# Performance work log

Hardware: AMD Instinct MI355X
Metric: run time of the kernel (lower is better)

Reference implementation:

```python
"""Two-layer hybrid diffusion / flow-matching backbone over latent tokens with an un-noised context prefix.

Layer i uses token mixer (i mod 2): 0 = multi-head latent attention (low-rank compressed KV,
decoupled 2-D axial rotary key), 1 = bidirectional order-2 Hyena long convolution. Every layer is
followed by an expert-choice routed SwiGLU mixture of experts. Pre-RMSNorm with adaLN shift/scale/gate
from SiLU(c) (latent tokens) or SiLU(c_ctx) (context tokens), plain gated residual adds, final RMSNorm.

Inputs:  x (BATCH, SEQ, D_MODEL), c (BATCH, D_MODEL), ctx (BATCH, CTX_LEN, D_MODEL), c_ctx (D_MODEL,),
         plus per-layer parameters.
Output:  latent stream (BATCH, SEQ, D_MODEL).
"""
import math
import jax, jax.numpy as jnp
from jax import lax

D_MODEL = 2048
BATCH = 2
SEQ = 4096
DEPTH = 2

GRID_W = 64
CTX_LEN = 256
N_MIXERS = 2
N_MLA_LAYERS = (DEPTH + N_MIXERS - 1) // N_MIXERS
N_HYENA_LAYERS = DEPTH // N_MIXERS
NORM_EPS = 1e-6
MLA_HEADS = 16
MLA_Q_RANK = 512
MLA_KV_RANK = 256
MLA_NOPE_DIM = 128
MLA_ROPE_DIM = 64
MLA_V_DIM = 128
MLA_IN_DIM = MLA_Q_RANK + MLA_KV_RANK + MLA_ROPE_DIM
ROPE_THETA = 10000.0
Q_BLOCK = 128
HYENA_ORDER = 2
HYENA_SHORT = 3
HYENA_BANDS = 16
HYENA_EMB = 1 + 2 * HYENA_BANDS
HYENA_FILTER_WIDTH = 64
HYENA_TARGET = 1e-2
HYENA_FAST_PCT = 0.3
HYENA_SLOW_PCT = 1.5
N_EXPERTS = 16
EC_CAPACITY_FACTOR = 2
EXPERT_FF = 1024


F32 = jnp.float32


def rmsnorm(x, g):
    x32 = x.astype(F32)
    y = x32 * lax.rsqrt(jnp.mean(x32 * x32, axis=-1, keepdims=True) + NORM_EPS)
    return (y * g.astype(F32)).astype(x.dtype)


def ada_modulation(cvec, w, b):
    m = jax.nn.silu(cvec) @ w + b
    return m.reshape(cvec.shape[0], 6, D_MODEL)


def modulate(h, shift, scale):
    return h * (1 + scale[:, None, :]) + shift[:, None, :]


def axial_rope_tables(rows):
    row = jnp.broadcast_to(jnp.arange(rows)[:, None], (rows, GRID_W)).reshape(-1).astype(F32)
    col = jnp.broadcast_to(jnp.arange(GRID_W)[None, :], (rows, GRID_W)).reshape(-1).astype(F32)
    n_freq = MLA_ROPE_DIM // 4
    inv = ROPE_THETA ** (-jnp.arange(n_freq, dtype=F32) / n_freq)
    ang = jnp.concatenate([row[:, None] * inv, col[:, None] * inv], axis=-1)
    return jnp.cos(ang), jnp.sin(ang)


def apply_rope(x, cos, sin):
    half = MLA_ROPE_DIM // 2
    x32 = x.astype(F32)
    x1, x2 = x32[..., :half], x32[..., half:]
    out = jnp.concatenate([x1 * cos - x2 * sin, x2 * cos + x1 * sin], axis=-1)
    return out.astype(x.dtype)


def mla_latents(h, w_in, g_q, g_kv, w_uq, w_ukv, with_queries):
    B, L, _ = h.shape
    if with_queries:
        proj = h @ w_in
        cq, rest = proj[..., :MLA_Q_RANK], proj[..., MLA_Q_RANK:]
    else:
        rest = h @ w_in[:, MLA_Q_RANK:]
    ckv, k_rope = rest[..., :MLA_KV_RANK], rest[..., MLA_KV_RANK:]
    kv = (rmsnorm(ckv, g_kv) @ w_ukv).reshape(B, L, MLA_HEADS, MLA_NOPE_DIM + MLA_V_DIM)
    k_nope, v = kv[..., :MLA_NOPE_DIM], kv[..., MLA_NOPE_DIM:]
    if with_queries:
        q = (rmsnorm(cq, g_q) @ w_uq).reshape(B, L, MLA_HEADS, MLA_NOPE_DIM + MLA_ROPE_DIM)
        return k_nope, k_rope, v, q[..., :MLA_NOPE_DIM], q[..., MLA_NOPE_DIM:]
    return k_nope, k_rope, v


def block_attention(q_nope, q_rope, k_nope, k_rope, v):
    B, L = q_nope.shape[:2]
    nb = L // Q_BLOCK
    scale = (MLA_NOPE_DIM + MLA_ROPE_DIM) ** -0.5

    def split(t):
        return jnp.moveaxis(t.reshape((B, nb, Q_BLOCK) + t.shape[2:]), 1, 0)

    def one_block(args):
        qn, qr = args
        s = jnp.einsum('bqhd,bkhd->bhqk', qn, k_nope) + jnp.einsum('bqhr,bkr->bhqk', qr, k_rope)
        p = jax.nn.softmax(s.astype(F32) * scale, axis=-1).astype(v.dtype)
        return jnp.einsum('bhqk,bkhd->bqhd', p, v)

    o = lax.map(one_block, (split(q_nope), split(q_rope)))
    return jnp.moveaxis(o, 0, 1).reshape(B, L, MLA_HEADS * MLA_V_DIM)


def mla_mixer(h, h_c, rows, ctx_out, w_in, g_q, g_kv, w_uq, w_ukv, w_o):
    cos, sin = axial_rope_tables(rows)
    kn, kr, v, qn, qr = mla_latents(h, w_in, g_q, g_kv, w_uq, w_ukv, True)
    qr = apply_rope(qr, cos[:, None, :], sin[:, None, :])
    kr = apply_rope(kr, cos, sin)
    ctx_side = mla_latents(h_c, w_in, g_q, g_kv, w_uq, w_ukv, ctx_out)
    kn_c, kr_c, v_c = ctx_side[0], ctx_side[1], ctx_side[2]
    o = block_attention(qn, qr,
                        jnp.concatenate([kn, kn_c], axis=1),
                        jnp.concatenate([kr, kr_c], axis=1),
                        jnp.concatenate([v, v_c], axis=1))
    y = o @ w_o
    y_c = None
    if ctx_out:
        y_c = block_attention(ctx_side[3], ctx_side[4], kn_c, kr_c, v_c) @ w_o
    return y, y_c


def hyena_filters(L, w1, b1, w2, b2, w3, b3, freq):
    t = jnp.arange(L, dtype=F32) / L
    w = 2 * math.pi * jnp.arange(L, dtype=F32) / L
    bands = jnp.linspace(1e-4, HYENA_BANDS - 1, HYENA_BANDS, dtype=F32)
    ang = w[:, None] * bands[None, :]
    z = jnp.concatenate([t[:, None], jnp.cos(ang), -jnp.sin(ang)], axis=-1)
    fr = freq.astype(F32)
    a = jnp.sin(fr * (z @ w1.astype(F32) + b1.astype(F32)))
    a = jnp.sin(fr * (a @ w2.astype(F32) + b2.astype(F32)))
    hf = (a @ w3.astype(F32) + b3.astype(F32)).reshape(L, HYENA_ORDER, 2, D_MODEL)
    max_decay = math.log(HYENA_TARGET) / HYENA_FAST_PCT
    min_decay = math.log(HYENA_TARGET) / HYENA_SLOW_PCT
    deltas = jnp.linspace(min_decay, max_decay, D_MODEL, dtype=F32)
    hf = hf * jnp.exp(-t[:, None] * jnp.abs(deltas))[:, None, None, :]
    fwd = hf[:, :, 0]
    bwd = hf[1:, :, 1][::-1]
    k2 = jnp.concatenate([fwd, jnp.zeros((1, HYENA_ORDER, D_MODEL), F32), bwd], axis=0)
    k2 = k2 * lax.rsqrt(jnp.sum(k2 * k2, axis=0, keepdims=True) + NORM_EPS)
    return jnp.fft.rfft(k2, axis=0)


def short_conv(u, w, b):
    L = u.shape[1]
    up = jnp.pad(u, ((0, 0), (1, 1), (0, 0)))
    return up[:, :L] * w[0] + up[:, 1:L + 1] * w[1] + up[:, 2:] * w[2] + b


def long_conv(z, kf, skip):
    L = z.shape[1]
    z32 = z.astype(F32)
    zf = jnp.fft.rfft(z32, n=2 * L, axis=1)
    y = jnp.fft.irfft(zf * kf[None], n=2 * L, axis=1)[:, :L]
    return (y + skip.astype(F32) * z32).astype(z.dtype)


def hyena_mixer(h, w_in, conv_w, conv_b, f_w1, f_b1, f_w2, f_b2, f_w3, f_b3, f_freq, skip, w_out):
    L = h.shape[1]
    u = short_conv(h @ w_in, conv_w, conv_b)
    v, x1, x2 = u[..., :D_MODEL], u[..., D_MODEL:2 * D_MODEL], u[..., 2 * D_MODEL:]
    kf = hyena_filters(L, f_w1, f_b1, f_w2, f_b2, f_w3, f_b3, f_freq)
    z = x1 * long_conv(v, kf[:, 0], skip[0])
    z = x2 * long_conv(z, kf[:, 1], skip[1])
    return z @ w_out


def expert_choice_ffn(h, w_router, w_gate, w_up, w_down):
    B, T, D = h.shape
    cap = EC_CAPACITY_FACTOR * T // N_EXPERTS
    aff = jax.nn.softmax((h @ w_router).astype(F32), axis=-1)
    g, idx = lax.top_k(jnp.swapaxes(aff, 1, 2), cap)
    xg = jax.vmap(lambda hb, ib: hb[ib])(h, idx)
    a = jnp.einsum('becd,edf->becf', xg, w_gate)
    u = jnp.einsum('becd,edf->becf', xg, w_up)
    y = jnp.einsum('becf,efd->becd', jax.nn.silu(a) * u, w_down) * g[..., None].astype(h.dtype)
    return jax.vmap(lambda ib, yb: jnp.zeros((T, D), h.dtype).at[ib.reshape(-1)].add(yb.reshape(-1, D)))(idx, y)


def setup_inputs(seed: int = 0) -> dict:
    key = jax.random.key(seed)
    ks = jax.random.split(key, 32)
    D, E, F = D_MODEL, N_EXPERTS, EXPERT_FF
    nm, nh = N_MLA_LAYERS, N_HYENA_LAYERS

    def nrm(k, shape, scale):
        return jax.random.normal(k, shape, F32) * scale

    return {
        'x': nrm(ks[0], (BATCH, SEQ, D), 1.0),
        'c': nrm(ks[1], (BATCH, D), 1.0),
        'ctx': nrm(ks[2], (BATCH, CTX_LEN, D), 1.0),
        'c_ctx': nrm(ks[3], (D,), 1.0),
        'ada_w': nrm(ks[4], (DEPTH, D, 6 * D), 0.5 * D ** -0.5),
        'ada_b': nrm(ks[5], (DEPTH, 6 * D), 0.01),
        'norm_g': 1.0 + nrm(ks[6], (DEPTH, 2, D), 0.01),
        'final_g': 1.0 + nrm(ks[7], (D,), 0.01),
        'mla_w_in': nrm(ks[8], (nm, D, MLA_IN_DIM), D ** -0.5),
        'mla_g_q': 1.0 + nrm(ks[9], (nm, MLA_Q_RANK), 0.01),
        'mla_g_kv': 1.0 + nrm(ks[10], (nm, MLA_KV_RANK), 0.01),
        'mla_w_uq': nrm(ks[11], (nm, MLA_Q_RANK, MLA_HEADS * (MLA_NOPE_DIM + MLA_ROPE_DIM)), MLA_Q_RANK ** -0.5),
        'mla_w_ukv': nrm(ks[12], (nm, MLA_KV_RANK, MLA_HEADS * (MLA_NOPE_DIM + MLA_V_DIM)), MLA_KV_RANK ** -0.5),
        'mla_w_o': nrm(ks[13], (nm, MLA_HEADS * MLA_V_DIM, D), (MLA_HEADS * MLA_V_DIM) ** -0.5),
        'hy_w_in': nrm(ks[14], (nh, D, 3 * D), D ** -0.5),
        'hy_conv_w': nrm(ks[15], (nh, HYENA_SHORT, 3 * D), 0.6),
        'hy_conv_b': nrm(ks[16], (nh, 3 * D), 0.01),
        'hy_f_w1': nrm(ks[17], (nh, HYENA_EMB, HYENA_FILTER_WIDTH), HYENA_EMB ** -0.5),
        'hy_f_b1': nrm(ks[18], (nh, HYENA_FILTER_WIDTH), 0.1),
        'hy_f_w2': nrm(ks[19], (nh, HYENA_FILTER_WIDTH, HYENA_FILTER_WIDTH), HYENA_FILTER_WIDTH ** -0.5),
        'hy_f_b2': nrm(ks[20], (nh, HYENA_FILTER_WIDTH), 0.1),
        'hy_f_w3': nrm(ks[21], (nh, HYENA_FILTER_WIDTH, HYENA_ORDER * 2 * D), HYENA_FILTER_WIDTH ** -0.5),
        'hy_f_b3': nrm(ks[22], (nh, HYENA_ORDER * 2 * D), 0.01),
        'hy_f_freq': 1.0 + nrm(ks[23], (nh, HYENA_FILTER_WIDTH), 0.1),
        'hy_skip': nrm(ks[24], (nh, HYENA_ORDER, D), 0.5),
        'hy_w_out': nrm(ks[25], (nh, D, D), D ** -0.5),
        'moe_w_router': nrm(ks[26], (DEPTH, D, E), D ** -0.5),
        'moe_w_gate': nrm(ks[27], (DEPTH, E, D, F), D ** -0.5),
        'moe_w_up': nrm(ks[28], (DEPTH, E, D, F), D ** -0.5),
        'moe_w_down': nrm(ks[29], (DEPTH, E, F, D), F ** -0.5),
    }


def reference(x, c, ctx, c_ctx, ada_w, ada_b, norm_g, final_g,
              mla_w_in, mla_g_q, mla_g_kv, mla_w_uq, mla_w_ukv, mla_w_o,
              hy_w_in, hy_conv_w, hy_conv_b, hy_f_w1, hy_f_b1, hy_f_w2, hy_f_b2,
              hy_f_w3, hy_f_b3, hy_f_freq, hy_skip, hy_w_out,
              moe_w_router, moe_w_gate, moe_w_up, moe_w_down):
    ROWS = x.shape[1] // GRID_W
    for i in range(DEPTH):
        kind = i % N_MIXERS
        m = i // N_MIXERS
        ctx_out = any(j % N_MIXERS == 0 for j in range(i + 1, DEPTH))
        ctx_in = ctx_out or kind == 0
        mod = ada_modulation(c, ada_w[i], ada_b[i])
        h = modulate(rmsnorm(x, norm_g[i, 0]), mod[:, 0], mod[:, 1])
        h_c, mod_c = None, None
        if ctx_in:
            mod_c = ada_modulation(c_ctx[None], ada_w[i], ada_b[i])
            h_c = modulate(rmsnorm(ctx, norm_g[i, 0]), mod_c[:, 0], mod_c[:, 1])
        if kind == 0:
            y, y_c = mla_mixer(h, h_c, ROWS, ctx_out, mla_w_in[m], mla_g_q[m], mla_g_kv[m],
                               mla_w_uq[m], mla_w_ukv[m], mla_w_o[m])
        else:
            hp = (hy_w_in[m], hy_conv_w[m], hy_conv_b[m], hy_f_w1[m], hy_f_b1[m], hy_f_w2[m],
                  hy_f_b2[m], hy_f_w3[m], hy_f_b3[m], hy_f_freq[m], hy_skip[m], hy_w_out[m])
            y = hyena_mixer(h, *hp)
            y_c = hyena_mixer(h_c, *hp) if ctx_out else None
        x = x + mod[:, 2][:, None, :] * y
        hm = modulate(rmsnorm(x, norm_g[i, 1]), mod[:, 3], mod[:, 4])
        x = x + mod[:, 5][:, None, :] * expert_choice_ffn(hm, moe_w_router[i], moe_w_gate[i],
                                                          moe_w_up[i], moe_w_down[i])
        if ctx_out:
            ctx = ctx + mod_c[:, 2][:, None, :] * y_c
            hmc = modulate(rmsnorm(ctx, norm_g[i, 1]), mod_c[:, 3], mod_c[:, 4])
            ctx = ctx + mod_c[:, 5][:, None, :] * expert_choice_ffn(hmc, moe_w_router[i], moe_w_gate[i],
                                                                    moe_w_up[i], moe_w_down[i])
    return rmsnorm(x, final_g)
```

## Files before the change

### kernel.hip

```cpp
#include <hip/hip_runtime.h>
#include <cstdio>
#include <cstdint>
namespace pg8 {
#define PG8_LAS __attribute__((address_space(3)))
typedef unsigned short bf16_t;
typedef short bf16x8 __attribute__((ext_vector_type(8)));
typedef float f32x4 __attribute__((ext_vector_type(4)));
typedef unsigned u32x4 __attribute__((ext_vector_type(4)));
constexpr int BM = 256, BK = 64, HALF = 128, HTB = HALF * BK * 2  , STAGE_BYTES = 8 * HTB, NXCD = 8, WGM = 8;

__host__ __device__ __forceinline__ int lds_byte(int r, int c) { const int st = (r >> 4) * 2 + (c >> 5), rr = r & 15, cc = c & 31, ob = rr * 64 + cc * 2; return st * 1024 + (ob ^ (((ob >> 9) & 1) << 5)); }
__host__ __device__ __forceinline__ void stage_rc(int b, int& R, int& C) { const int st = b / 1024, sb = b % 1024, swz = sb ^ (((sb >> 9) & 1) << 5); R = (st >> 1) * 16 + swz / 64; C = (st & 1) * 32 + (swz % 64) / 2; }
__host__ __device__ __forceinline__ int perm32(int rho) { const int n = rho >> 4, i = rho & 15; return 8 * (i >> 2) + 4 * n + (i & 3); }

struct Unit { int pm, pn; };
struct Gemm { const bf16_t* A; const bf16_t* Bt; int M, N, K; };

struct StaticOrder {
    int nM, nN, nwg, G, c;
    __host__ __device__ void init(int M, int N, int G_, int c_) { nM = M / BM; nN = N / BM; nwg = nM * nN; G = G_; c = c_; }
    __host__ __device__ bool next(int i, Unit& u) const {
        const long L = (long)i * G + c; if (L >= nwg) return false;
        int wgid = (int)L; { const int q = nwg / NXCD, r = nwg % NXCD, xcd = wgid % NXCD, off = wgid / NXCD; wgid = (xcd < r ? xcd * (q + 1) : r * (q + 1) + (xcd - r) * q) + off; }
        const int nig = WGM * nN, gid = wgid / nig, fm = gid * WGM, gsz = (nM - fm) < WGM ? (nM - fm) : WGM;
        u.pm = fm + ((wgid % nig) % gsz); u.pn = (wgid % nig) / gsz; return true;
    }
    __device__ __forceinline__ void a_ready(const Unit&) const {}
    __device__ __forceinline__ void done(const Unit&) const {}
};

__device__ __forceinline__ unsigned cvt_pk_bf16(float lo, float hi) { unsigned r; asm volatile("v_cvt_pk_bf16_f32 %0, %1, %2" : "=v"(r) : "v"(lo), "v"(hi)); return r; }
typedef float f32x2 __attribute__((ext_vector_type(2)));
struct EpiF32Plain {
    static constexpr bool PERM = false, AFTER_DRAIN = false;
    float* C; int ldc; int pn_mask;
    __device__ __forceinline__ void operator()(const f32x4 (&acc)[2][2][4][2], const Unit& u, int wr, int wc, int fr, int fq) const {
        const int row0 = u.pm * BM + wr * 64 + fr, col0 = (u.pn & pn_mask) * BM + wc * 32 + 4 * fq;
#pragma unroll
        for (int ai = 0; ai < 2; ++ai)
#pragma unroll
            for (int m = 0; m < 4; ++m) { float* rowp = C + (size_t)(row0 + ai * HALF + m * 16) * ldc + col0;
#pragma unroll
                for (int bj = 0; bj < 2; ++bj)
#pragma unroll
                    for (int n = 0; n < 2; ++n) *(f32x4*)(rowp + bj * HALF + n * 16) = acc[ai][bj][m][n]; }
    }
};
struct EpiBf16Plain {
    static constexpr bool PERM = true, AFTER_DRAIN = false;
    bf16_t* O; int ldc; int pn_mask;
    __device__ __forceinline__ void operator()(const f32x4 (&acc)[2][2][4][2], const Unit& u, int wr, int wc, int fr, int fq) const {
        const int row0 = u.pm * BM + wr * 64 + fr, col0 = (u.pn & pn_mask) * BM + wc * 32 + 8 * fq;
#pragma unroll
        for (int ai = 0; ai < 2; ++ai)
#pragma unroll
            for (int m = 0; m < 4; ++m) { bf16_t* rowp = O + (size_t)(row0 + ai * HALF + m * 16) * ldc + col0;
#pragma unroll
                for (int bj = 0; bj < 2; ++bj) { const f32x4 v0 = acc[ai][bj][m][0], v1 = acc[ai][bj][m][1];
                    u32x4 w; w.x = cvt_pk_bf16(v0[0], v0[1]); w.y = cvt_pk_bf16(v0[2], v0[3]); w.z = cvt_pk_bf16(v1[0], v1[1]); w.w = cvt_pk_bf16(v1[2], v1[3]);
                    *(u32x4*)(rowp + bj * HALF) = w; } }
    }
};
struct EpiQRope {
    static constexpr bool PERM = true, AFTER_DRAIN = false;
    bf16_t* O; const float* cs;
    __device__ __forceinline__ void operator()(const f32x4 (&acc)[2][2][4][2], const Unit& u, int wr, int wc, int fr, int fq) const {
        const int row0 = u.pm * BM + wr * 64 + fr;
#pragma unroll
        for (int ai = 0; ai < 2; ++ai)
#pragma unroll
            for (int m = 0; m < 4; ++m) { const int row = row0 + ai * HALF + m * 16; const int bb = row >= 4352 ? 1 : 0; const int l = row - bb * 4352; const bool lat = l < 4096; const int lp = lat ? l : 0;
#pragma unroll
                for (int bj = 0; bj < 2; ++bj) { const int c0 = u.pn * BM + bj * HALF + wc * 32 + 8 * fq; const int hh = c0 / 192, jj = c0 - hh * 192;
                    f32x4 v0 = acc[ai][bj][m][0], v1 = acc[ai][bj][m][1];
                    if (jj >= 128 && lat) { const f32x4* cp = (const f32x4*)(cs + ((size_t)lp * 32 + ((jj - 128) >> 1)) * 2); const f32x4 ca = cp[0], cb = cp[1];
                        const f32x4 a = v0, b = v1;
                        v0[0] = a[0] * ca[0] - a[1] * ca[1]; v0[1] = a[1] * ca[0] + a[0] * ca[1]; v0[2] = a[2] * ca[2] - a[3] * ca[3]; v0[3] = a[3] * ca[2] + a[2] * ca[3];
                        v1[0] = b[0] * cb[0] - b[1] * cb[1]; v1[1] = b[1] * cb[0] + b[0] * cb[1]; v1[2] = b[2] * cb[2] - b[3] * cb[3]; v1[3] = b[3] * cb[2] + b[2] * cb[3]; }
                    u32x4 w; w.x = cvt_pk_bf16(v0[0], v0[1]); w.y = cvt_pk_bf16(v0[2], v0[3]); w.z = cvt_pk_bf16(v1[0], v1[1]); w.w = cvt_pk_bf16(v1[2], v1[3]);
                    *(u32x4*)(O + (size_t)row * 3072 + c0) = w; } }
    }
};
struct EpiResid {
    static constexpr bool PERM = false, AFTER_DRAIN = false;
    const float* base; float* out; const float* gate; int gstride;
    __device__ __forceinline__ void operator()(const f32x4 (&acc)[2][2][4][2], const Unit& u, int wr, int wc, int fr, int fq) const {
        const int row0 = u.pm * BM + wr * 64 + fr, col0 = u.pn * BM + wc * 32 + 4 * fq; const float* gp = gate + (size_t)(u.pm >> 4) * gstride + col0;
        f32x4 gv[2][2];
#pragma unroll
        for (int bj = 0; bj < 2; ++bj)
#pragma unroll
            for (int n = 0; n < 2; ++n) gv[bj][n] = *(const f32x4*)(gp + bj * HALF + n * 16);
#pragma unroll
        for (int ai = 0; ai < 2; ++ai)
#pragma unroll
            for (int m = 0; m < 4; ++m) { const size_t off = (size_t)(row0 + ai * HALF + m * 16) * 2048 + col0;
#pragma unroll
                for (int bj = 0; bj < 2; ++bj)
#pragma unroll
                    for (int n = 0; n < 2; ++n) { const f32x4 bs = *(const f32x4*)(base + off + bj * HALF + n * 16); *(f32x4*)(out + off + bj * HALF + n * 16) = bs + gv[bj][n] * acc[ai][bj][m][n]; }
                asm volatile("" ::: "memory"); }
    }
};
struct EpiSwiGLU {
    static constexpr bool PERM = true, AFTER_DRAIN = false;
    bf16_t* O;
    __device__ __forceinline__ float silu(float g) const { return g * __builtin_amdgcn_rcpf(1.0f + __builtin_amdgcn_exp2f(-1.4426950408889634f * g)); }
    __device__ __forceinline__ void operator()(const f32x4 (&acc)[2][2][4][2], const Unit& u, int wr, int wc, int fr, int fq) const {
        const int row0 = u.pm * BM + wr * 64 + fr, col0 = (u.pn & 7) * 128 + wc * 32 + 8 * fq;
#pragma unroll
        for (int ai = 0; ai < 2; ++ai)
#pragma unroll
            for (int m = 0; m < 4; ++m) { const f32x4 g0 = acc[ai][0][m][0], g1 = acc[ai][0][m][1], u0 = acc[ai][1][m][0], u1 = acc[ai][1][m][1];
                u32x4 w; w.x = cvt_pk_bf16(silu(g0[0]) * u0[0], silu(g0[1]) * u0[1]); w.y = cvt_pk_bf16(silu(g0[2]) * u0[2], silu(g0[3]) * u0[3]);
                w.z = cvt_pk_bf16(silu(g1[0]) * u1[0], silu(g1[1]) * u1[1]); w.w = cvt_pk_bf16(silu(g1[2]) * u1[2], silu(g1[3]) * u1[3]);
                *(u32x4*)(O + (size_t)(row0 + ai * HALF + m * 16) * 1024 + col0) = w; }
    }
};
struct HfOrder {
    int G, c, skip;
    __device__ __forceinline__ bool next(int i, Unit& u) const {
        int L;
        if (G > skip + 8) { if (c < skip) return false; L = (c - skip) + i * (G - skip); } else L = i * G + c;
        if (L >= 512) return false;
        const int dir = L >> 8, w = L & 255; u.pm = dir * 16 + (w & 15); u.pn = dir * 16 + (w >> 4); return true;
    }
    __device__ __forceinline__ void a_ready(const Unit&) const {}
    __device__ __forceinline__ void done(const Unit&) const {}
};
struct MoeOrder {
    int G, c;
    __device__ __forceinline__ bool next(int i, Unit& u) const {
        int e, j;
        if (G == 256) { if (i >= 2) return false; e = i * 8 + (c & 7); j = c >> 3; }
        else { const int L = i * G + c; if (L >= 512) return false; e = L >> 5; j = L & 31; }
        u.pm = e * 4 + (j & 3); u.pn = e * 8 + (j >> 2); return true;
    }
    __device__ __forceinline__ void a_ready(const Unit&) const {}
    __device__ __forceinline__ void done(const Unit&) const {}
};

template <class Epi, class Sched, bool ALIGN_EPI = false, bool SP2 = false>
__device__ __forceinline__ void gemm_phase(PG8_LAS unsigned char* lds, const Gemm g, const Sched& S, const Epi& E) {
    const int tid = threadIdx.x, wid = __builtin_amdgcn_readfirstlane(tid >> 6), lane = tid & 63, wr = wid >> 2, wc = wid & 3, fr = lane & 15, fq = lane >> 4;
    const int K = g.K, nt = K / BK;
    unsigned voffA[2], voffB[2];
#pragma unroll
    for (int i = 0; i < 2; ++i) { int R, C; stage_rc(tid * 16 + i * 8192, R, C); const int Rb = Epi::PERM ? ((R & ~31) + perm32(R & 31)) : R;
        voffA[i] = (unsigned)(R * K + C) * 2u; voffB[i] = (unsigned)(Rb * K + C) * 2u; }
    const size_t kstep = (size_t)(BK * 2);
    const size_t hstep = (size_t)HALF * K * 2;
    const size_t tstep = 2 * hstep;
    const unsigned ldsw = (unsigned)wid * 1024u;
    const int aoff = lds_byte(wr * 64 + fr, fq * 8), boff = lds_byte(wc * 32 + fr, fq * 8);
#define PG8_SA(b, h) (((b) * 2 + (h)) * HTB)
#define PG8_SB(b, h) ((4 + (b) * 2 + (h)) * HTB)
#define PG8_STAGE(bufoff, gbase, voff) do { _Pragma("unroll") for (int _i = 0; _i < 2; ++_i) \
        __builtin_amdgcn_global_load_lds((const unsigned*)((const char*)(gbase) + (voff)[_i]), (PG8_LAS unsigned*)(lds + (bufoff) + ldsw + _i * 8192), 16, 0, 0); } while (0)
#define PG8_LDA(dst, b, h) do { _Pragma("unroll") for (int m = 0; m < 4; ++m) _Pragma("unroll") for (int k = 0; k < 2; ++k) dst[m][k] = *(const PG8_LAS bf16x8*)(lds + PG8_SA(b, h) + aoff + m * 2048 + k * 1024); } while (0)
#define PG8_LDB(dst, b, h) do { _Pragma("unroll") for (int n = 0; n < 2; ++n) _Pragma("unroll") for (int k = 0; k < 2; ++k) dst[n][k] = *(const PG8_LAS bf16x8*)(lds + PG8_SB(b, h) + boff + n * 2048 + k * 1024); } while (0)
#define PG8_MMA(ai, bj, At, Bt) do { __builtin_amdgcn_s_setprio(1); _Pragma("unroll") for (int m = 0; m < 4; ++m) _Pragma("unroll") for (int n = 0; n < 2; ++n) _Pragma("unroll") for (int k = 0; k < 2; ++k) \
        acc[ai][bj][m][n] = __builtin_amdgcn_mfma_f32_16x16x32_bf16(Bt[n][k], At[m][k], acc[ai][bj][m][n], 0, 0, 0); __builtin_amdgcn_s_setprio(0); } while (0)
#define PG8_WAIT_V(n) asm volatile("s_waitcnt vmcnt(" #n ")" ::: "memory")
#define PG8_WAIT_L(n) asm volatile("s_waitcnt lgkmcnt(" #n ")" ::: "memory")
#define PG8_BAR __builtin_amdgcn_s_barrier()
#define PG8_SCHED __builtin_amdgcn_sched_barrier(0)
    Unit cur, nxt; int ui = 0;
    if (!S.next(0, cur)) return;
    f32x4 acc[2][2][4][2];
#pragma unroll
    for (int a = 0; a < 2; ++a)
#pragma unroll
        for (int b = 0; b < 2; ++b)
#pragma unroll
            for (int m = 0; m < 4; ++m)
#pragma unroll
                for (int n = 0; n < 2; ++n) acc[a][b][m][n] = (f32x4){0.f, 0.f, 0.f, 0.f};
    bf16x8 At[4][2], B0[2][2], B1[2][2];
    const char* cA = (const char*)g.A + (size_t)cur.pm * tstep; const char* cB = (const char*)g.Bt + (size_t)cur.pn * tstep;
    S.a_ready(cur);
    if constexpr (SP2) {
        PG8_STAGE(PG8_SB(0, 0), cB, voffB); PG8_STAGE(PG8_SB(0, 1), cB + hstep, voffB); PG8_STAGE(PG8_SA(0, 0), cA, voffA); PG8_STAGE(PG8_SA(0, 1), cA + hstep, voffA);
        if (wr == 1) PG8_BAR;
        PG8_WAIT_V(2); PG8_BAR;
        PG8_STAGE(PG8_SB(1, 0), cB + kstep, voffB); PG8_STAGE(PG8_SA(1, 0), cA + kstep, voffA); PG8_STAGE(PG8_SB(1, 1), cB + hstep + kstep, voffB);
        PG8_WAIT_V(6); PG8_BAR;
    } else {
        PG8_STAGE(PG8_SB(0, 0), cB, voffB); PG8_STAGE(PG8_SA(0, 0), cA, voffA); PG8_STAGE(PG8_SB(0, 1), cB + hstep, voffB); PG8_STAGE(PG8_SA(0, 1), cA + hstep, voffA);
        if (wr == 1) PG8_BAR;
        PG8_WAIT_V(4); PG8_BAR;
        PG8_STAGE(PG8_SB(1, 0), cB + kstep, voffB); PG8_STAGE(PG8_SA(1, 0), cA + kstep, voffA); PG8_STAGE(PG8_SB(1, 1), cB + hstep + kstep, voffB);
        PG8_WAIT_V(6); PG8_BAR;
    }
    for (;;) {
        const bool has_next = S.next(ui + 1, nxt);
        const char* nA = has_next ? (const char*)g.A + (size_t)nxt.pm * tstep : cA; const char* nB = has_next ? (const char*)g.Bt + (size_t)nxt.pn * tstep : cB;
        for (int t = 0; t < nt; t += 2) {
            const bool last = (t == nt - 2);
            const char* a1 = cA + (size_t)(t + 1) * kstep;
            const char* a2 = last ? nA : cA + (size_t)(t + 2) * kstep; const char* b2 = last ? nB : cB + (size_t)(t + 2) * kstep;
            const char* a3 = a2 + kstep; const char* b3 = b2 + kstep;
            if (last && has_next) S.a_ready(nxt);
            if constexpr (SP2) {
            PG8_LDB(B0, 0, 0); PG8_LDB(B1, 0, 1); PG8_SCHED; PG8_LDA(At, 0, 0); PG8_STAGE(PG8_SA(1, 1), a1 + hstep, voffA);
            PG8_WAIT_V(8); PG8_WAIT_L(0); PG8_BAR; PG8_MMA(0, 0, At, B0); PG8_MMA(0, 1, At, B1); PG8_BAR; PG8_SCHED;
            PG8_LDA(At, 0, 1); PG8_STAGE(PG8_SB(0, 0), b2, voffB); PG8_STAGE(PG8_SB(0, 1), b2 + hstep, voffB); PG8_STAGE(PG8_SA(0, 0), a2, voffA);
            PG8_WAIT_V(8); PG8_WAIT_L(0); PG8_BAR; PG8_MMA(1, 0, At, B0); PG8_MMA(1, 1, At, B1); PG8_BAR; PG8_SCHED;
            PG8_LDB(B0, 1, 0); PG8_LDB(B1, 1, 1); PG8_SCHED; PG8_LDA(At, 1, 0); PG8_STAGE(PG8_SA(0, 1), a2 + hstep, voffA);
            PG8_WAIT_V(8); PG8_WAIT_L(0); PG8_BAR; PG8_MMA(0, 0, At, B0); PG8_MMA(0, 1, At, B1); PG8_BAR; PG8_SCHED;
            PG8_LDA(At, 1, 1); PG8_STAGE(PG8_SB(1, 0), b3, voffB); PG8_STAGE(PG8_SB(1, 1), b3 + hstep, voffB); PG8_STAGE(PG8_SA(1, 0), a3, voffA);
            PG8_WAIT_V(8); PG8_WAIT_L(0); PG8_BAR; PG8_MMA(1, 0, At, B0); PG8_MMA(1, 1, At, B1); PG8_BAR; PG8_SCHED;
            } else {
            PG8_LDB(B0, 0, 0); PG8_SCHED; PG8_LDA(At, 0, 0); PG8_STAGE(PG8_SA(1, 1), a1 + hstep, voffA);
            PG8_WAIT_L(8); PG8_BAR; PG8_WAIT_L(0); PG8_MMA(0, 0, At, B0); PG8_BAR; PG8_SCHED;
            PG8_LDB(B1, 0, 1); PG8_STAGE(PG8_SB(0, 0), b2, voffB);
            PG8_BAR; PG8_WAIT_L(0); PG8_MMA(0, 1, At, B1); PG8_BAR;
            PG8_LDA(At, 0, 1); PG8_STAGE(PG8_SA(0, 0), a2, voffA);
            PG8_BAR; PG8_WAIT_L(0); PG8_MMA(1, 0, At, B0); PG8_BAR; PG8_SCHED;
            PG8_STAGE(PG8_SB(0, 1), b2 + hstep, voffB);
            PG8_WAIT_V(6); PG8_BAR; PG8_MMA(1, 1, At, B1); PG8_BAR;
            PG8_LDB(B0, 1, 0); PG8_SCHED; PG8_LDA(At, 1, 0); PG8_STAGE(PG8_SA(0, 1), a2 + hstep, voffA);
            PG8_WAIT_L(8); PG8_BAR; PG8_WAIT_L(0); PG8_MMA(0, 0, At, B0); PG8_BAR; PG8_SCHED;
            PG8_LDB(B1, 1, 1); PG8_STAGE(PG8_SB(1, 0), b3, voffB);
            PG8_BAR; PG8_WAIT_L(0); PG8_MMA(0, 1, At, B1); PG8_BAR;
            PG8_LDA(At, 1, 1); PG8_STAGE(PG8_SA(1, 0), a3, voffA);
            PG8_BAR; PG8_WAIT_L(0); PG8_MMA(1, 0, At, B0); PG8_BAR; PG8_SCHED;
            PG8_STAGE(PG8_SB(1, 1), b3 + hstep, voffB);
            PG8_WAIT_V(6); PG8_BAR; PG8_MMA(1, 1, At, B1); PG8_BAR;
            }
        }
        if constexpr (ALIGN_EPI) { if (wr == 0) PG8_BAR; }
        if constexpr (!Epi::AFTER_DRAIN) { E(acc, cur, wr, wc, fr, fq); S.done(cur); }
        if (!has_next) break;
#pragma unroll
        for (int a = 0; a < 2; ++a)
#pragma unroll
            for (int b = 0; b < 2; ++b)
#pragma unroll
                for (int m = 0; m < 4; ++m)
#pragma unroll
                    for (int n = 0; n < 2; ++n) acc[a][b][m][n] = (f32x4){0.f, 0.f, 0.f, 0.f};
        cur = nxt; cA = nA; cB = nB; ++ui;
        if constexpr (ALIGN_EPI) { if (wr == 1) PG8_BAR; }
    }
    PG8_WAIT_V(0);
    if constexpr (!ALIGN_EPI) { if (wr == 0) PG8_BAR; }
    PG8_BAR;
    if constexpr (Epi::AFTER_DRAIN) { E.fused(acc, cur, wr, wc, fr, fq, lds, wid, lane); S.done(cur); }
#undef PG8_SA
#undef PG8_SB
#undef PG8_STAGE
#undef PG8_LDA
#undef PG8_LDB
#undef PG8_MMA
#undef PG8_WAIT_V
#undef PG8_WAIT_L
#undef PG8_BAR
#undef PG8_SCHED
}
}
#define GAS __attribute__((address_space(1)))
#define LAS __attribute__((address_space(3)))
typedef unsigned short bf16;
typedef unsigned v4u __attribute__((ext_vector_type(4)));
typedef unsigned v2u __attribute__((ext_vector_type(2)));
typedef float f32x4 __attribute__((ext_vector_type(4)));
typedef float f32x2 __attribute__((ext_vector_type(2)));
typedef float f32x16 __attribute__((ext_vector_type(16)));
typedef short bf16x8 __attribute__((ext_vector_type(8)));
typedef short s16x4 __attribute__((ext_vector_type(4)));
typedef GAS unsigned gu32;
#define RLX_AGENT __ATOMIC_RELAXED, __HIP_MEMORY_SCOPE_AGENT
#define LDS_WAIT() asm volatile("s_waitcnt lgkmcnt(0)" ::: "memory")
#define VM_WAIT() asm volatile("s_waitcnt vmcnt(0)" ::: "memory")
__device__ __forceinline__ unsigned pk2(float lo, float hi) { unsigned r; asm volatile("v_cvt_pk_bf16_f32 %0, %1, %2" : "=v"(r) : "v"(lo), "v"(hi)); return r; }
__device__ __forceinline__ float bf_lo(unsigned w) { return __uint_as_float(w << 16); }
__device__ __forceinline__ float bf_hi(unsigned w) { return __uint_as_float(w & 0xffff0000u); }
__device__ __forceinline__ float bf1(bf16 h) { return __uint_as_float(((unsigned)h) << 16); }
__device__ __forceinline__ int opq(int x) { asm volatile("" : "+v"(x)); return x; }
__device__ __forceinline__ float wave_sum(float v) {
#pragma unroll
    for (int o = 1; o < 64; o <<= 1) v += __shfl_xor(v, o);
    return v;
}
__device__ __forceinline__ int wave_sum_i(int v) {
#pragma unroll
    for (int o = 1; o < 64; o <<= 1) v += __shfl_xor(v, o);
    return v;
}

#define XB_TMO      128
#define XB_XCNT(j)  (256  + 64 * (j))
#define XB_XSUB(j)  (1280 + 64 * (j))
#define XB_XGEN(j)  (2304 + 64 * (j))
#define XB_TOP      3328
#define XB_TOPGEN   3392
#define XCD_BAR_WORDS 3456
#define XB_SPIN_CAP (1u << 18)

__device__ __forceinline__ unsigned xb_ld(unsigned* p)              { return __hip_atomic_load(p, __ATOMIC_RELAXED, __HIP_MEMORY_SCOPE_AGENT); }
__device__ __forceinline__ unsigned xb_add(unsigned* p, unsigned v) { return __hip_atomic_fetch_add(p, v, __ATOMIC_RELAXED, __HIP_MEMORY_SCOPE_AGENT); }
__device__ __forceinline__ unsigned xb_xcc_id() { return (unsigned)__builtin_amdgcn_s_getreg((3 << 11) | 20) & 0xFu; }
#define XB_SPIN(cond, bar) do { unsigned _sp = 0; while (cond) { __builtin_amdgcn_s_sleep(1); \
    if ((++_sp & 255u) == 0u) { if (xb_ld(&(bar)[XB_TMO])) break; if (_sp > XB_SPIN_CAP) { atomicAdd(&(bar)[XB_TMO], 1u); break; } } } } while (0)

struct XcdBarrier {
    unsigned* bar; unsigned x;
    volatile LAS unsigned* st;
};

__device__ __forceinline__ XcdBarrier xcd_barrier_post(unsigned* bar, volatile LAS unsigned* st) {
    XcdBarrier b; b.bar = bar; b.x = xb_xcc_id(); b.st = st;
    if (threadIdx.x == 0) (void)xb_add(&bar[XB_XCNT(b.x)], 1u);
    return b;
}
__device__ __forceinline__ void xcd_barrier_complete(unsigned* bar, unsigned x, unsigned& nloc, unsigned& nx) {
    const unsigned G = gridDim.x * gridDim.y * gridDim.z;
    unsigned sum, cnt, mine, sp = 0u;
    for (;;) {
        sum = 0u; cnt = 0u; mine = 0u;
#pragma unroll
        for (unsigned j = 0; j < 16; ++j) { const unsigned c = xb_ld(&bar[XB_XCNT(j)]); sum += c; cnt += (c > 0u) ? 1u : 0u; mine = (j == x) ? c : mine; }
        if (sum == G) break;
        __builtin_amdgcn_s_sleep(1);
        if ((++sp & 255u) == 0u) { if (xb_ld(&bar[XB_TMO])) break; if (sp > XB_SPIN_CAP) { atomicAdd(&bar[XB_TMO], 1u); break; } }
    }
    nloc = mine > 0u ? mine : 1u; nx = cnt > 0u ? cnt : 1u;
}

__device__ __forceinline__ void xcd_barrier(const XcdBarrier& b) {
    asm volatile("s_waitcnt vmcnt(0)" ::: "memory");
    __syncthreads();
    if (threadIdx.x == 0) {
        unsigned* bar = b.bar;
        __builtin_amdgcn_s_waitcnt(0);
        unsigned nloc = b.st[0], nx = b.st[1];
        if (nloc == 0u) { xcd_barrier_complete(bar, b.x, nloc, nx); b.st[0] = nloc; b.st[1] = nx; }
        const unsigned old = xb_add(&bar[XB_XSUB(b.x)], 1u);
        const unsigned gen = old / nloc;
        if (old + 1u == (gen + 1u) * nloc) {
            __builtin_amdgcn_fence(__ATOMIC_RELEASE, "agent");
            asm volatile("s_waitcnt vmcnt(0)" ::: "memory");
            const unsigned og = xb_add(&bar[XB_TOP], 1u);
            const unsigned tg = og / nx;
            if (og + 1u == (tg + 1u) * nx) xb_add(&bar[XB_TOPGEN], 1u);
            else XB_SPIN(xb_ld(&bar[XB_TOPGEN]) == tg, bar);
            __builtin_amdgcn_fence(__ATOMIC_ACQUIRE, "agent");
            xb_add(&bar[XB_XGEN(b.x)], 1u);
            asm volatile("s_waitcnt vmcnt(0)" ::: "memory");
        } else {
            XB_SPIN(xb_ld(&bar[XB_XGEN(b.x)]) == gen, bar);
            __builtin_amdgcn_fence(__ATOMIC_ACQUIRE, "agent");
            asm volatile("s_waitcnt vmcnt(0)" ::: "memory");
        }
    }
    __syncthreads();
}

constexpr int NWAVES = 8;
constexpr int DM = 2048, NB = 2, SEQ = 4096, CTXL = 256, LT = SEQ + CTXL  , MT = NB * LT  , MX = NB * SEQ  ;
constexpr int NH = 16, QRANK = 512, KVRANK = 256, INDIM = 832, INPAD = 1024, QW = NH * 192  , KVW = NH * 256  ;
constexpr int NE = 16, CAP = 512, FFD = 1024, MROWS = NB * NE * CAP  ;
constexpr float EPS = 1e-6f;
constexpr size_t MiB = 1u << 20;
constexpr size_t WS_CTL = 0, CTL_ZERO_BYTES = 1 * MiB;
constexpr size_t WS_MOD = 64 * 1024;
constexpr size_t WS_CS = 1 * MiB, WS_A2S = 2 * MiB  , WS_A2RS = 4 * MiB  , WS_W3S = 58 * MiB  , WS_TW = 6 * MiB  , WS_AFF = 7 * MiB  , WS_TOK = 7 * MiB + 512 * 1024  ;
constexpr size_t WS_WIN = 8 * MiB, WS_WUQ = 12 * MiB, WS_WUKV = 15 * MiB, WS_WO = 17 * MiB, WS_HYWOUT = 25 * MiB, WS_HYWIN = 33 * MiB;
constexpr size_t WS_WGU = 64 * MiB  , WS_WD = 320 * MiB  ;
constexpr size_t WS_H = 448 * MiB  , WS_PROJ = 482 * MiB  , WS_CQN = 516 * MiB, WS_CKVN = 525 * MiB, WS_KROPE = 530 * MiB;
constexpr size_t WS_Q = 532 * MiB, WS_KV = 583 * MiB, WS_O = 651 * MiB, WS_X1 = 683 * MiB  , WS_XG = 747 * MiB, WS_ACT = 811 * MiB, WS_Y = 843 * MiB, WS_HF = 907 * MiB  , WS_END = 1035 * MiB;
constexpr size_t WS_U = 532 * MiB  , WS_ZT = 628 * MiB  , WS_Z = 482 * MiB  ;
constexpr int CW_TMO = 0, CW_BAR = 4096;
constexpr int LDS_BYTES = 155648, MISC_OFF = 153600;
constexpr int NPHASE = 21;

struct Frame {
    LAS unsigned char* lds; unsigned char* ldsg;
    int tid, wave, vcu, G;
    float* out; unsigned char* ws;
};
__device__ __forceinline__ const float* arg_in(int i) {
    const __attribute__((address_space(4))) unsigned long long* ka = (const __attribute__((address_space(4))) unsigned long long*)__builtin_amdgcn_kernarg_segment_ptr();
    asm volatile("" : "+s"(ka));
    return (const float*)(const __attribute__((address_space(1))) float*)ka[i];
}
#define WSP(T, off) ((T*)(F.ws + (off)))

__device__ __forceinline__ int uq_srccol(int n) { const int hh = n / 192, jj = n - hh * 192; if (jj < 128) return n; const int r = jj - 128; return hh * 192 + 128 + (r >> 1) + 32 * (r & 1); }
template <bool VEC>
__device__ __forceinline__ void transpose_item(const float* src, int N, int c0, int k0, bf16* dst, int K, LAS float* scr, int lane) {
    if constexpr (VEC) {
        const float* s = src + (size_t)k0 * N + c0 + (lane & 15) * 4;
        f32x4 v[16];
#pragma unroll
        for (int i = 0; i < 16; ++i) v[i] = __builtin_nontemporal_load((const f32x4*)(s + (size_t)(4 * i + (lane >> 4)) * N));
#pragma unroll
        for (int i = 0; i < 16; ++i) { LAS float* d = scr + (4 * i + (lane >> 4)) * 65 + (lane & 15) * 4; d[0] = v[i][0]; d[1] = v[i][1]; d[2] = v[i][2]; d[3] = v[i][3]; }
    } else {
        const int sc = uq_srccol(c0 + lane);
        const float* s = src + (size_t)k0 * N + sc;
#pragma unroll 16
        for (int kk = 0; kk < 64; ++kk) scr[kk * 65 + lane] = s[(size_t)kk * N];
    }
    LDS_WAIT(); asm volatile("" ::: "memory");
    const int c = lane & 7;
#pragma unroll
    for (int jj = 0; jj < 8; ++jj) { const int n = (lane >> 3) + 8 * jj; const LAS float* s = scr + (8 * c) * 65 + n;
        v4u o; o.x = pk2(s[0 * 65], s[1 * 65]); o.y = pk2(s[2 * 65], s[3 * 65]); o.z = pk2(s[4 * 65], s[5 * 65]); o.w = pk2(s[6 * 65], s[7 * 65]);
        *(v4u*)(dst + (size_t)n * K + k0 + 8 * c) = o; }
    LDS_WAIT(); asm volatile("" ::: "memory");
}
__device__ __forceinline__ float silu_f(float x) { return x / (1.0f + __expf(-x)); }

constexpr int CI0 = 32 * 13, CI1 = 8 * 48, CI2 = 4 * 64, CI_EARLY = CI0 + CI1 + CI2;
constexpr int CI3 = 32 * 32, CI4 = 32 * 32, CI5 = 32 * 96, CI_GU = 32 * 1024, CI_D = 32 * 512, CI_LATE = CI3 + CI4 + CI5 + CI_GU + CI_D;
__device__ __forceinline__ void convert_early(Frame& F) {
    const int lane = opq(F.tid) & 63;
    const int gw = F.vcu * NWAVES + F.wave, NGW = F.G * NWAVES;
    LAS float* scr = (LAS float*)(F.lds + F.wave * 16640);
#pragma unroll 1
    for (int it = gw; it < CI_EARLY; it += NGW) {
        int r = it; const float* src; int N, c0, k0, K; bf16* dst; bool vec = true;
        if (r < CI0) { const int kb = r / 13, nb = r % 13; src = arg_in(8); N = INDIM; c0 = nb * 64; k0 = kb * 64; K = DM; dst = WSP(bf16, WS_WIN) + (size_t)nb * 64 * DM; }
        else if ((r -= CI0) < CI1) { const int kb = r / 48, nb = r % 48; src = arg_in(11); N = QW; c0 = nb * 64; k0 = kb * 64; K = QRANK; dst = WSP(bf16, WS_WUQ) + (size_t)nb * 64 * QRANK; vec = false; }
        else { r -= CI1; const int kb = r / 64, nb = r % 64; src = arg_in(12); N = KVW; c0 = nb * 64; k0 = kb * 64; K = KVRANK; dst = WSP(bf16, WS_WUKV) + (size_t)nb * 64 * KVRANK; }
        if (vec) transpose_item<true>(src, N, c0, k0, dst, K, scr, lane); else transpose_item<false>(src, N, c0, k0, dst, K, scr, lane);
    }
}
struct CvItem { const float* s; bf16* dst; int N, K; };
__device__ __forceinline__ CvItem cv_decode_late(Frame& F, int it, int lane) {
    int r = it; const float* src; int N, c0, k0, K; bf16* dst;
    if (r < CI3) { const int kb = r / 32, nb = r % 32; src = arg_in(13); N = DM; c0 = nb * 64; k0 = kb * 64; K = DM; dst = WSP(bf16, WS_WO) + (size_t)nb * 64 * DM; }
    else if ((r -= CI3) < CI4) { const int kb = r / 32, nb = r % 32; src = arg_in(25); N = DM; c0 = nb * 64; k0 = kb * 64; K = DM; dst = WSP(bf16, WS_HYWOUT) + (size_t)nb * 64 * DM; }
    else if ((r -= CI4) < CI5) { const int kb = r / 96, nb = r % 96; src = arg_in(14); N = 3 * DM; c0 = nb * 64; k0 = kb * 64; K = DM; dst = WSP(bf16, WS_HYWIN) + (size_t)nb * 64 * DM; }
    else if ((r -= CI5) < CI_GU) { const int le = r >> 10, q = r & 1023, kb = q >> 5, nb = q & 31;
        src = (((nb >> 1) & 1) ? arg_in(28) : arg_in(27)) + (size_t)le * DM * FFD; N = FFD; c0 = (nb >> 2) * 128 + (nb & 1) * 64; k0 = kb * 64; K = DM; dst = WSP(bf16, WS_WGU) + ((size_t)le * 2048 + nb * 64) * DM; }
    else { r -= CI_GU; const int le = r >> 9, q = r & 511, kb = q >> 5, nb = q & 31;
        src = arg_in(29) + (size_t)le * FFD * DM; N = DM; c0 = nb * 64; k0 = kb * 64; K = FFD; dst = WSP(bf16, WS_WD) + ((size_t)le * 2048 + nb * 64) * FFD; }
    CvItem d; d.s = src + (size_t)(k0 + (lane >> 4)) * N + c0 + (lane & 15) * 4; d.dst = dst + k0; d.N = N; d.K = K; return d;
}
__device__ __forceinline__ void cv_issue(const CvItem& d, f32x4 (&v)[16]) {
#pragma unroll
    for (int i = 0; i < 16; ++i) v[i] = __builtin_nontemporal_load((const f32x4*)(d.s + (size_t)(4 * i) * d.N));
}
__device__ __forceinline__ void cv_finish(const CvItem& d, const f32x4 (&v)[16], LAS float* scr, int lane) {
#pragma unroll
    for (int i = 0; i < 16; ++i) { LAS float* p = scr + (4 * i + (lane >> 4)) * 65 + (lane & 15) * 4; p[0] = v[i][0]; p[1] = v[i][1]; p[2] = v[i][2]; p[3] = v[i][3]; }
    LDS_WAIT(); asm volatile("" ::: "memory");
    const int c = lane & 7;
#pragma unroll
    for (int jj = 0; jj < 8; ++jj) { const int n = (lane >> 3) + 8 * jj; const LAS float* s = scr + (8 * c) * 65 + n;
        v4u o; o.x = pk2(s[0 * 65], s[1 * 65]); o.y = pk2(s[2 * 65], s[3 * 65]); o.z = pk2(s[4 * 65], s[5 * 65]); o.w = pk2(s[6 * 65], s[7 * 65]);
        *(v4u*)(d.dst + (size_t)n * d.K + 8 * c) = o; }
    LDS_WAIT(); asm volatile("" ::: "memory");
}
__device__ __forceinline__ void convert_late(Frame& F) {
    const int lane = opq(F.tid) & 63;
    const int gw = F.vcu * NWAVES + F.wave, NGW = F.G * NWAVES;
    LAS float* scr = (LAS float*)(F.lds + F.wave * 16640);
    __syncthreads();
    int it = gw; CvItem da, db; f32x4 va[16], vb[16];
    if (it < CI_LATE) { da = cv_decode_late(F, it, lane); cv_issue(da, va); }
#pragma unroll 1
    while (it < CI_LATE) {
        const int it2 = it + NGW; const bool h2 = it2 < CI_LATE;
        if (h2) { db = cv_decode_late(F, it2, lane); cv_issue(db, vb); }
        cv_finish(da, va, scr, lane);
        if (!h2) break;
        const int it3 = it2 + NGW; const bool h3 = it3 < CI_LATE;
        if (h3) { da = cv_decode_late(F, it3, lane); cv_issue(da, va); }
        cv_finish(db, vb, scr, lane);
        it = it3;
    }
    __syncthreads();
}
__device__ __forceinline__ void p0_prologue(Frame& F) {
    const int lane = opq(F.tid) & 63;
#ifndef NO_PA
    convert_early(F);
#endif
    __syncthreads();
#ifndef NO_PB
    {
        LAS float* sv = (LAS float*)F.lds;
        LAS float* part = sv + 3 * DM;
        { const float* cin = arg_in(1); const float* cctx = arg_in(3);
        for (int i = F.tid; i < 3 * DM; i += 512) { const float cv = i < 2 * DM ? cin[i] : cctx[i - 2 * DM]; sv[i] = silu_f(cv); } }
        __syncthreads();
        float* mod = WSP(float, WS_MOD); const float* adaw = arg_in(4); const float* adab = arg_in(5);
        const int q = F.tid % 24, kg = F.tid / 24;
        for (int un = F.vcu; un < 256; un += F.G) {
            const int layer = un >> 7, n0 = (un & 127) * 96;
            const float* W = adaw + (size_t)layer * DM * 6 * DM + n0 + q * 4;
            f32x4 a0 = {0.f, 0.f, 0.f, 0.f}, a1 = a0, a2 = a0;
            if (kg < 21) {
#pragma unroll 8
                for (int k = kg; k < DM; k += 21) { const f32x4 w = *(const f32x4*)(W + (size_t)k * (6 * DM)); a0 += sv[k] * w; a1 += sv[DM + k] * w; a2 += sv[2 * DM + k] * w; }
                LAS float* pp = part + kg * 288 + q * 4;
                *(LAS f32x4*)pp = a0; *(LAS f32x4*)(pp + 96) = a1; *(LAS f32x4*)(pp + 192) = a2;
            }
            __syncthreads();
            if (F.tid < 288) { const int m = F.tid / 96, nn = F.tid % 96; float s = adab[(size_t)layer * 6 * DM + n0 + nn];
#pragma unroll
                for (int g = 0; g < 21; ++g) s += part[g * 288 + F.tid];
                mod[((size_t)layer * 3 + m) * 6 * DM + n0 + nn] = s; }
            __syncthreads();
        }
    }
#endif
    __syncthreads();
#ifndef NO_PC
    {
        LAS float* h1s = (LAS float*)F.lds;
        const float* w1 = arg_in(17); const float* b1 = arg_in(18); const float* w2 = arg_in(19); const float* b2 = arg_in(20); const float* fr = arg_in(23);
        bf16* a2s = WSP(bf16, WS_A2S); bf16* a2rs = WSP(bf16, WS_A2RS);
        const int lp = F.tid >> 6, j = F.tid & 63;
        for (int un = F.vcu; un < SEQ / 8; un += F.G) {
            const int l = un * 8 + lp;
            const float t = (float)l / (float)SEQ, w = 6.283185307179586f * (float)l / (float)SEQ;
            float pre = b1[j] + t * w1[j];
#pragma unroll
            for (int i = 0; i < 16; ++i) { const float band = 1e-4f + (float)i * ((15.0f - 1e-4f) / 15.0f); const float ang = w * band;
                pre += cosf(ang) * w1[(1 + i) * 64 + j] - sinf(ang) * w1[(17 + i) * 64 + j]; }
            const float f = fr[j];
            __syncthreads();
            h1s[lp * 64 + j] = sinf(f * pre);
            __syncthreads();
            float p2 = b2[j];
#pragma unroll 8
            for (int i = 0; i < 64; ++i) p2 += h1s[lp * 64 + i] * w2[i * 64 + j];
            const float a = sinf(f * p2);
            const unsigned hi = pk2(a, 0.f) & 0xffffu; const unsigned lo = pk2(a - bf_lo(hi), 0.f) & 0xffffu;
            bf16* r0 = a2s + (size_t)l * 256; r0[j] = (bf16)hi; r0[64 + j] = (bf16)hi; r0[128 + j] = (bf16)lo; r0[192 + j] = 0;
            bf16* r1 = a2rs + (size_t)((SEQ - l) & (SEQ - 1)) * 256;
            if (l >= 1) { r1[j] = (bf16)hi; r1[64 + j] = (bf16)hi; r1[128 + j] = (bf16)lo; r1[192 + j] = 0; } else { r1[j] = 0; r1[64 + j] = 0; r1[128 + j] = 0; r1[192 + j] = 0; }
        }
        const float* w3 = arg_in(21); bf16* w3s = WSP(bf16, WS_W3S);
        for (int it = F.vcu * 512 + F.tid; it < 8192 * 8; it += F.G * 512) {
            const int j8 = it >> 13, r = it & 8191;
            const int dir = r >> 12, o = (r >> 11) & 1, d = r & 2047; const float* src = w3 + o * 4096 + dir * 2048 + d; bf16* dst = w3s + (size_t)r * 256;
            unsigned h[8], lw[8];
#pragma unroll
            for (int q = 0; q < 8; ++q) { const float v = src[(size_t)(j8 * 8 + q) * 8192]; h[q] = pk2(v, 0.f) & 0xffffu; lw[q] = pk2(v - bf_lo(h[q]), 0.f) & 0xffffu; }
            const v4u H = {h[0] | (h[1] << 16), h[2] | (h[3] << 16), h[4] | (h[5] << 16), h[6] | (h[7] << 16)}, Lw = {lw[0] | (lw[1] << 16), lw[2] | (lw[3] << 16), lw[4] | (lw[5] << 16), lw[6] | (lw[7] << 16)};
            *(v4u*)(dst + j8 * 8) = H; *(v4u*)(dst + 64 + j8 * 8) = Lw; *(v4u*)(dst + 128 + j8 * 8) = H; *(v4u*)(dst + 192 + j8 * 8) = (v4u){0u, 0u, 0u, 0u};
        }
    }
#endif
#ifndef NO_PD
    {
        f32x2* cs = WSP(f32x2, WS_CS);
        for (int i = F.vcu * 512 + F.tid; i < SEQ * 32; i += F.G * 512) { const int l = i >> 5, q = i & 31; const float pos = (float)((q < 16) ? (l >> 6) : (l & 63));
            const float inv = powf(10000.0f, -(float)(q & 15) / 16.0f); const float ang = pos * inv; cs[i] = (f32x2){cosf(ang), sinf(ang)}; }
        f32x2* tw = WSP(f32x2, WS_TW);
        for (int i = F.vcu * 512 + F.tid; i < 8192; i += F.G * 512) { float s, c; if (i < 4096) sincospif((float)i / 2048.0f, &s, &c); else sincospif((float)(i - 4096) / 4096.0f, &s, &c); tw[i] = (f32x2){c, -s}; }
    }
#endif
}

__device__ __forceinline__ void norm_store(const f32x4 (&v)[8], float rstd, const float* g, const float* shift, const float* scale, bf16* orow, int lane) {
#pragma unroll
    for (int j = 0; j < 8; ++j) { const int c = 4 * (64 * j + lane); const f32x4 g4 = *(const f32x4*)(g + c), sh = *(const f32x4*)(shift + c), sc = *(const f32x4*)(scale + c);
        const f32x4 y = v[j] * rstd * g4 * (1.0f + sc) + sh; v2u o; o.x = pk2(y[0], y[1]); o.y = pk2(y[2], y[3]); *(v2u*)(orow + c) = o; }
}
__device__ __forceinline__ void p1_norm0(Frame& F) {
    const int lane = opq(F.tid) & 63;
    const int gw = F.vcu * NWAVES + F.wave, NGW = F.G * NWAVES;
    const float* mod = WSP(float, WS_MOD); bf16* H = WSP(bf16, WS_H); const float* xin = arg_in(0); const float* cin = arg_in(2); const float* ng = arg_in(6);
    for (int row = gw; row < MT; row += NGW) {
        const int b = row >= LT ? 1 : 0, r = row - b * LT; const bool lat = r < SEQ;
        const float* xr = lat ? xin + ((size_t)b * SEQ + r) * DM : cin + ((size_t)b * CTXL + (r - SEQ)) * DM;
        const float* mr = mod + (size_t)(lat ? b : 2) * 6 * DM;
        f32x4 v[8]; float s = 0.f;
#pragma unroll
        for (int j = 0; j < 8; ++j) { v[j] = *(const f32x4*)(xr + 4 * (64 * j + lane)); s += (v[j][0] * v[j][0] + v[j][1] * v[j][1]) + (v[j][2] * v[j][2] + v[j][3] * v[j][3]); }
        const float rstd = 1.0f / sqrtf(wave_sum(s) * (1.0f / DM) + EPS);
        norm_store(v, rstd, ng, mr, mr + DM, H + (size_t)row * DM, lane);
    }
}
__device__ __forceinline__ void p3_latent(Frame& F) {
    const int lane = opq(F.tid) & 63;
    const int gw = F.vcu * NWAVES + F.wave, NGW = F.G * NWAVES;
    const float* proj = WSP(float, WS_PROJ); bf16* cqn = WSP(bf16, WS_CQN); bf16* ckvn = WSP(bf16, WS_CKVN); bf16* kro = WSP(bf16, WS_KROPE); const f32x2* cs = WSP(f32x2, WS_CS);
    const float* gq = arg_in(9); const float* gkv = arg_in(10);
    for (int row = gw; row < MT; row += NGW) {
        const float* pr = proj + (size_t)row * INPAD; const int l = row % LT;
        const f32x4 q0 = *(const f32x4*)(pr + 4 * lane), q1 = *(const f32x4*)(pr + 256 + 4 * lane), kv = *(const f32x4*)(pr + 512 + 4 * lane);
        float sq = (q0[0] * q0[0] + q0[1] * q0[1]) + (q0[2] * q0[2] + q0[3] * q0[3]) + (q1[0] * q1[0] + q1[1] * q1[1]) + (q1[2] * q1[2] + q1[3] * q1[3]);
        float sk = (kv[0] * kv[0] + kv[1] * kv[1]) + (kv[2] * kv[2] + kv[3] * kv[3]);
        const float rq = 1.0f / sqrtf(wave_sum(sq) * (1.0f / QRANK) + EPS), rk = 1.0f / sqrtf(wave_sum(sk) * (1.0f / KVRANK) + EPS);
        { const f32x4 g0 = *(const f32x4*)(gq + 4 * lane), g1 = *(const f32x4*)(gq + 256 + 4 * lane), g2 = *(const f32x4*)(gkv + 4 * lane);
          const f32x4 y0 = q0 * rq * g0, y1 = q1 * rq * g1, y2 = kv * rk * g2;
          v2u o; o.x = pk2(y0[0], y0[1]); o.y = pk2(y0[2], y0[3]); *(v2u*)(cqn + (size_t)row * QRANK + 4 * lane) = o;
          o.x = pk2(y1[0], y1[1]); o.y = pk2(y1[2], y1[3]); *(v2u*)(cqn + (size_t)row * QRANK + 256 + 4 * lane) = o;
          o.x = pk2(y2[0], y2[1]); o.y = pk2(y2[2], y2[3]); *(v2u*)(ckvn + (size_t)row * KVRANK + 4 * lane) = o; }
        if (lane < 32) { const float x1 = pr[768 + lane], x2 = pr[800 + lane]; float o1 = x1, o2 = x2;
            if (l < SEQ) { const f32x2 c = cs[(size_t)l * 32 + lane]; o1 = x1 * c.x - x2 * c.y; o2 = x2 * c.x + x1 * c.y; }
            ((unsigned*)(kro + (size_t)row * 64))[lane] = pk2(o1, o2); }
    }
}
__device__ __forceinline__ void p8_norm_router(Frame& F, int layer) {
    const int lane = opq(F.tid) & 63;
    const int gw = F.vcu * NWAVES + F.wave, NGW = F.G * NWAVES;
    const float* X = WSP(float, WS_X1); bf16* H = WSP(bf16, WS_H); float* aff = WSP(float, WS_AFF);
    const float* mod = WSP(float, WS_MOD) + (size_t)layer * 3 * 6 * DM; const float* g = arg_in(6) + (size_t)(layer * 2 + 1) * DM;
    LAS float* wr = (LAS float*)F.lds;
    __syncthreads();
    { const float* W = arg_in(26) + (size_t)layer * DM * NE;
      for (int i = F.tid; i < DM * NE / 4; i += 512) { const int c = i >> 2, q = i & 3; *(LAS f32x4*)(wr + c * 16 + (c >> 2) * 4 + q * 4) = *(const f32x4*)(W + (size_t)i * 4); } }
    __syncthreads();
    for (int row = gw; row < MX; row += NGW) {
        const int b = row >> 12, t = row & 4095; const float* xr = X + (size_t)row * DM; const float* shift = mod + (size_t)b * 6 * DM + 3 * DM; const float* scale = shift + DM;
        f32x4 v[8]; float s = 0.f;
#pragma unroll
        for (int j = 0; j < 8; ++j) { v[j] = *(const f32x4*)(xr + 4 * (64 * j + lane)); s += (v[j][0] * v[j][0] + v[j][1] * v[j][1]) + (v[j][2] * v[j][2] + v[j][3] * v[j][3]); }
        const float rstd = 1.0f / sqrtf(wave_sum(s) * (1.0f / DM) + EPS);
        f32x4 lg[4] = {{0.f, 0.f, 0.f, 0.f}, {0.f, 0.f, 0.f, 0.f}, {0.f, 0.f, 0.f, 0.f}, {0.f, 0.f, 0.f, 0.f}};
#pragma unroll
        for (int j = 0; j < 8; ++j) { const int c = 4 * (64 * j + lane); const f32x4 g4 = *(const f32x4*)(g + c), sh = *(const f32x4*)(shift + c), sc = *(const f32x4*)(scale + c);
            const f32x4 y = v[j] * rstd * g4 * (1.0f + sc) + sh; v2u o; o.x = pk2(y[0], y[1]); o.y = pk2(y[2], y[3]); *(v2u*)(H + (size_t)row * DM + c) = o;
            const LAS float* wp = wr + c * 16 + (c >> 2) * 4;
#pragma unroll
            for (int q = 0; q < 4; ++q) {
#pragma unroll
                for (int e4 = 0; e4 < 4; ++e4) lg[e4] += y[q] * *(const LAS f32x4*)(wp + q * 16 + e4 * 4); } }
        float lv[16];
#pragma unroll
        for (int e = 0; e < 16; ++e) lv[e] = wave_sum(lg[e >> 2][e & 3]);
        float mx = lv[0];
#pragma unroll
        for (int e = 1; e < 16; ++e) mx = fmaxf(mx, lv[e]);
        float den = 0.f;
#pragma unroll
        for (int e = 0; e < 16; ++e) { lv[e] = __expf(lv[e] - mx); den += lv[e]; }
        float mine = 0.f;
#pragma unroll
        for (int e = 0; e < 16; ++e) mine = (lane == e) ? lv[e] : mine;
        if (lane < 16) aff[((size_t)b * NE + lane) * SEQ + t] = mine / den;
    }
    __syncthreads();
}
__device__ __forceinline__ void p9_select_gather(Frame& F) {
    const int lane = opq(F.tid) & 63;
    const float* aff = WSP(float, WS_AFF); int* tok = WSP(int, WS_TOK); const bf16* H = WSP(bf16, WS_H); bf16* XG = WSP(bf16, WS_XG);
    LAS int* red = (LAS int*)F.lds;
    LAS int* sel = (LAS int*)(F.lds + 256);
    for (int un = F.vcu; un < NB * NE * 8; un += F.G) {
        const int be = un >> 3, part = un & 7, b = be >> 4, e = be & 15;
        const float* ar = aff + (size_t)be * SEQ + 8 * F.tid;
        const f32x4 a0 = *(const f32x4*)ar, a1 = *(const f32x4*)(ar + 4);
        unsigned key[8] = {__float_as_uint(a0[0]), __float_as_uint(a0[1]), __float_as_uint(a0[2]), __float_as_uint(a0[3]), __float_as_uint(a1[0]), __float_as_uint(a1[1]), __float_as_uint(a1[2]), __float_as_uint(a1[3])};
        __syncthreads();
        unsigned prefix = 0u;
        for (int bit = 30; bit >= 0; --bit) {
            const unsigned cand = prefix | (1u << bit); int c = 0;
#pragma unroll
            for (int i = 0; i < 8; ++i) c += (key[i] >= cand) ? 1 : 0;
            c = wave_sum_i(c);
            LAS int* slot = red + (bit & 1) * 8;
            if (lane == 0) slot[F.wave] = c;
            __syncthreads();
            int tot = 0;
#pragma unroll
            for (int w = 0; w < 8; ++w) tot += slot[w];
            if (tot >= CAP) prefix = cand;
        }
        int cgt = 0, ceq = 0;
#pragma unroll
        for (int i = 0; i < 8; ++i) { cgt += (key[i] > prefix) ? 1 : 0; ceq += (key[i] == prefix) ? 1 : 0; }
        int pk = (ceq << 16) | cgt, inc = pk;
#pragma unroll
        for (int o = 1; o < 64; o <<= 1) { const int y = __shfl_up(inc, o); if (lane >= o) inc += y; }
        __syncthreads();
        if (lane == 63) red[16 + F.wave] = inc;
        __syncthreads();
        int wpre = 0, total = 0;
#pragma unroll
        for (int w = 0; w < 8; ++w) { const int x = red[16 + w]; if (w < F.wave) wpre += x; total += x; }
        const int exc = wpre + inc - pk;
        const int need = CAP - (total & 0xffff);
        int eqb = exc >> 16, gtb = exc & 0xffff;
        int slotv[8];
#pragma unroll
        for (int i = 0; i < 8; ++i) { const bool gt = key[i] > prefix, eq = key[i] == prefix; const bool s = gt || (eq && eqb < need);
            const int before = gtb + (eqb < need ? eqb : need);
            slotv[i] = s ? before : -1; gtb += gt ? 1 : 0; eqb += eq ? 1 : 0; }
#pragma unroll
        for (int i = 0; i < 8; ++i) if (slotv[i] >= 0) sel[slotv[i]] = 8 * F.tid + i;
        if (part == 0) { int* tr = tok + (size_t)be * SEQ + 8 * F.tid; *(int4*)tr = make_int4(slotv[0], slotv[1], slotv[2], slotv[3]); *(int4*)(tr + 4) = make_int4(slotv[4], slotv[5], slotv[6], slotv[7]); }
        __syncthreads();
        { v4u rr[8][4];
#pragma unroll
        for (int i = 0; i < 8; ++i) { const int sl = part * 64 + F.wave * 8 + i; const int t = sel[sl];
            const v4u* src = (const v4u*)(H + ((size_t)b * SEQ + t) * DM) + lane;
#pragma unroll
            for (int q = 0; q < 4; ++q) rr[i][q] = src[64 * q]; }
#pragma unroll
        for (int i = 0; i < 8; ++i) { const int sl = part * 64 + F.wave * 8 + i; v4u* dst = (v4u*)(XG + ((size_t)e * 1024 + b * CAP + sl) * DM) + lane;
#pragma unroll
            for (int q = 0; q < 4; ++q) dst[64 * q] = rr[i][q]; } }
        __syncthreads();
    }
}
template <bool FINAL>
__device__ __forceinline__ void p12_combine_norm(Frame& F, int layer) {
    const int lane = opq(F.tid) & 63;
    const int gw = F.vcu * NWAVES + F.wave, NGW = F.G * NWAVES;
    float* X = WSP(float, WS_X1); bf16* H = WSP(bf16, WS_H); const float* aff = WSP(float, WS_AFF); const int* tok = WSP(int, WS_TOK); const bf16* Y = WSP(bf16, WS_Y);
    const float* modl = WSP(float, WS_MOD) + (size_t)layer * 3 * 6 * DM; const float* gfin = FINAL ? arg_in(7) : arg_in(6) + (size_t)((layer + 1) * 2) * DM;
    for (int row = gw; row < MX; row += NGW) {
        const int b = row >> 12, t = row & 4095; float* xr = X + (size_t)row * DM; const float* g5 = modl + (size_t)b * 6 * DM + 5 * DM;
        f32x4 v[8], acc[8];
#pragma unroll
        for (int j = 0; j < 8; ++j) { v[j] = *(const f32x4*)(xr + 4 * (64 * j + lane)); acc[j] = (f32x4){0.f, 0.f, 0.f, 0.f}; }
        int sv = -1; float av = 0.f;
        if (lane < 16) { sv = tok[((size_t)b * NE + lane) * SEQ + t]; av = aff[((size_t)b * NE + lane) * SEQ + t]; }
#pragma unroll
        for (int e = 0; e < 16; ++e) { const int s = __builtin_amdgcn_readlane(sv, e); const float a = __builtin_bit_cast(float, __builtin_amdgcn_readlane(__builtin_bit_cast(int, av), e));
            if (s >= 0) { const bf16* yr = Y + ((size_t)e * 1024 + b * CAP + s) * DM;
#pragma unroll
                for (int j = 0; j < 8; ++j) { const v2u w = *(const v2u*)(yr + 4 * (64 * j + lane)); acc[j] += a * (f32x4){bf_lo(w.x), bf_hi(w.x), bf_lo(w.y), bf_hi(w.y)}; } } }
        float s2 = 0.f;
#pragma unroll
        for (int j = 0; j < 8; ++j) { const f32x4 g4 = *(const f32x4*)(g5 + 4 * (64 * j + lane)); v[j] += g4 * acc[j]; s2 += (v[j][0] * v[j][0] + v[j][1] * v[j][1]) + (v[j][2] * v[j][2] + v[j][3] * v[j][3]); }
        const float rstd = 1.0f / sqrtf(wave_sum(s2) * (1.0f / DM) + EPS);
        if constexpr (FINAL) {
#pragma unroll
            for (int j = 0; j < 8; ++j) { const int c = 4 * (64 * j + lane); *(f32x4*)(F.out + (size_t)row * DM + c) = v[j] * rstd * *(const f32x4*)(gfin + c); }
        } else {
#pragma unroll
            for (int j = 0; j < 8; ++j) *(f32x4*)(xr + 4 * (64 * j + lane)) = v[j];
            const float* m1 = WSP(float, WS_MOD) + (size_t)(layer + 1) * 3 * 6 * DM + (size_t)b * 6 * DM;
            norm_store(v, rstd, gfin, m1, m1 + DM, H + (size_t)row * DM, lane);
        }
    }
}
__device__ __forceinline__ void p15_transpose(Frame& F) {
    const int lane = opq(F.tid) & 63;
    const int gw = F.vcu * NWAVES + F.wave, NGW = F.G * NWAVES;
    const bf16* ZT = WSP(bf16, WS_ZT); bf16* Z = WSP(bf16, WS_Z);
    LAS bf16* scr = (LAS bf16*)(F.lds + F.wave * 8704);
    for (int tl = gw; tl < (DM / 64) * (MX / 64); tl += NGW) {
        const int dt = tl & 31, tt = tl >> 5;
#pragma unroll
        for (int i = 0; i < 8; ++i) { const int d = 8 * i + (lane >> 3); const v4u w = *(const v4u*)(ZT + (size_t)(dt * 64 + d) * MX + tt * 64 + (lane & 7) * 8);
            LAS bf16* p = scr + d * 68 + (lane & 7) * 8; *(LAS v2u*)p = (v2u){w.x, w.y}; *(LAS v2u*)(p + 4) = (v2u){w.z, w.w}; }
        LDS_WAIT(); asm volatile("" ::: "memory");
#pragma unroll
        for (int i = 0; i < 8; ++i) { const int tk = 8 * i + (lane >> 3), d0 = (lane & 7) * 8; unsigned short h[8];
#pragma unroll
            for (int q = 0; q < 8; ++q) h[q] = scr[(d0 + q) * 68 + tk];
            v4u o; o.x = h[0] | ((unsigned)h[1] << 16); o.y = h[2] | ((unsigned)h[3] << 16); o.z = h[4] | ((unsigned)h[5] << 16); o.w = h[6] | ((unsigned)h[7] << 16);
            *(v4u*)(Z + (size_t)(tt * 64 + tk) * DM + dt * 64 + d0) = o; }
        LDS_WAIT(); asm volatile("" ::: "memory");
    }
}

namespace att {
constexpr int NW = 8, QBLK = 32, KVBLK = 64, KROW = 384  ;
constexpr float SCALE = 0.07216878364870322f;
constexpr float THR = 8.f;
#ifndef ATT_SDEPTH
#define ATT_SDEPTH 1
#endif
constexpr int SDEPTH = ATT_SDEPTH;
constexpr int SHM_V = KVBLK * 128 * 2, SHM_K = KVBLK * KROW, SHM_QR = 2 * SHM_V + 2 * SHM_K + NW * 64 * 4  , SHM_ATTN = SHM_QR + NW * 4096;
#define KSWZ(row, colB) ((row) * 384 + ((colB) ^ ((((row) ^ (((row) >> 3) & 3)) & 7) << 4)))
#define SBAR() __builtin_amdgcn_sched_barrier(0)
__device__ __forceinline__ int crow(int r, int hi) { return (r & 3) + 8 * (r >> 2) + 4 * hi; }
__device__ __forceinline__ void partialSM(f32x16& p0, f32x16& p1, float& m_reg, float& mn, float& alpha) {
  constexpr float C = SCALE * 1.4426950408889634f;
  float pmax = p0[0];
#pragma unroll
  for (int r = 1; r < 16; ++r) pmax = fmaxf(pmax, p0[r]);
#pragma unroll
  for (int r = 0; r < 16; ++r) pmax = fmaxf(pmax, p1[r]);
  { auto rr = __builtin_amdgcn_permlane32_swap(__float_as_uint(pmax), __float_as_uint(pmax), false, false);
    pmax = fmaxf(__uint_as_float(rr[0]), __uint_as_float(rr[1])); }
  if (__builtin_expect(__all(pmax - m_reg <= THR / SCALE), 1)) { mn = m_reg; alpha = 1.f; }
  else { mn = fmaxf(m_reg, pmax); alpha = __builtin_amdgcn_exp2f((m_reg - mn) * C); m_reg = mn; }
  const float mnC = -mn * C;
#pragma unroll
  for (int r = 0; r < 16; ++r) p0[r] = fmaf(p0[r], C, mnC);
#pragma unroll
  for (int r = 0; r < 16; ++r) p1[r] = fmaf(p1[r], C, mnC);
#pragma unroll
  for (int r = 0; r < 16; ++r) p0[r] = __builtin_amdgcn_exp2f(p0[r]);
}
__device__ __forceinline__ void finishSM(f32x16& p0, f32x16& p1, float alpha, float& l_reg, bf16x8& pa0, bf16x8& pa1, bf16x8& pa2, bf16x8& pa3) {
#pragma unroll
  for (int r = 0; r < 16; ++r) p1[r] = __builtin_amdgcn_exp2f(p1[r]);
  float ps = 0;
#pragma unroll
  for (int r = 0; r < 16; ++r) ps += p0[r];
#pragma unroll
  for (int r = 0; r < 16; ++r) ps += p1[r];
  { auto rr = __builtin_amdgcn_permlane32_swap(__float_as_uint(ps), __float_as_uint(ps), false, false);
    ps = __uint_as_float(rr[0]) + __uint_as_float(rr[1]); }
  l_reg = l_reg * alpha + ps;
#define PK4(P, BASE, OUT) do { unsigned a0 = pk2(P[BASE + 0], P[BASE + 1]), a1 = pk2(P[BASE + 2], P[BASE + 3]);   \
    unsigned b0 = pk2(P[BASE + 4], P[BASE + 5]), b1 = pk2(P[BASE + 6], P[BASE + 7]);                              \
    auto r0 = __builtin_amdgcn_permlane32_swap(a0, b0, false, false); auto r1 = __builtin_amdgcn_permlane32_swap(a1, b1, false, false); \
    v4u w = {r0[0], r1[0], r0[1], r1[1]}; OUT = *reinterpret_cast<bf16x8*>(&w); } while (0)
  PK4(p0, 0, pa0); PK4(p0, 8, pa1); PK4(p1, 0, pa2); PK4(p1, 8, pa3);
#undef PK4
}
__device__ __forceinline__ void qkt(f32x16& p0, f32x16& p1, const char* Ks, const bf16x8* qr, const char* qL, const int (&kb)[4]) {
  p0 = f32x16{}; p1 = f32x16{};
#pragma unroll
  for (int d0 = 0; d0 < 12; ++d0) {
    const bf16x8 qf = d0 < 8 ? qr[d0 < 8 ? d0 : 0] : *reinterpret_cast<const bf16x8*>(qL + (d0 - 8) * 1024);
    const bf16x8 b0 = *reinterpret_cast<const bf16x8*>(Ks + kb[d0 & 3] + (d0 >> 2) * 128);
    const bf16x8 b1 = *reinterpret_cast<const bf16x8*>(Ks + kb[d0 & 3] + (d0 >> 2) * 128 + 32 * 384);
    p0 = __builtin_amdgcn_mfma_f32_32x32x16_bf16(b0, qf, p0, 0, 0, 0);
    p1 = __builtin_amdgcn_mfma_f32_32x32x16_bf16(b1, qf, p1, 0, 0, 0); }
}
__device__ __forceinline__ int v_st(int k, int c) { const int kk = (k & ~0xC) | ((k & 4) << 1) | ((k & 8) >> 1); return ((kk >> 3) * 4 + (c >> 5)) * 512 + ((kk & 7) * 32 + (c & 31)) * 2; }
__device__ __forceinline__ int v_rd_base(int lane) { return ((lane & 3) << 3) | (((lane >> 2) & 3) << 6) | (((lane >> 4) & 1) << 5) | (((lane >> 5) & 1) << 8); }
constexpr int v_rd_off(int d0, int ks, int half) { return d0 * 512 + ks * 4096 + half * 2048; }
template <int OFF> __device__ __forceinline__ s16x4 tr_read(int vb) {
  s16x4 r; asm volatile("ds_read_b64_tr_b16 %0, %1 offset:%2" : "=&v"(r) : "v"(vb), "i"(OFF) : "memory"); return r;
}
template <int D0> __device__ __forceinline__ void pv_one(f32x16& od, int vb, bf16x8 pa0, bf16x8 pa1, bf16x8 pa2, bf16x8 pa3) {
  const s16x4 l0 = tr_read<v_rd_off(D0, 0, 0)>(vb), h0 = tr_read<v_rd_off(D0, 0, 1)>(vb), l1 = tr_read<v_rd_off(D0, 1, 0)>(vb), h1 = tr_read<v_rd_off(D0, 1, 1)>(vb);
  const s16x4 l2 = tr_read<v_rd_off(D0, 2, 0)>(vb), h2 = tr_read<v_rd_off(D0, 2, 1)>(vb), l3 = tr_read<v_rd_off(D0, 3, 0)>(vb), h3 = tr_read<v_rd_off(D0, 3, 1)>(vb);
  asm volatile("s_waitcnt lgkmcnt(0)" ::: "memory"); SBAR();
#define PKV(L, H) (bf16x8){L[0], L[1], L[2], L[3], H[0], H[1], H[2], H[3]}
  od = __builtin_amdgcn_mfma_f32_32x32x16_bf16(pa0, PKV(l0, h0), od, 0, 0, 0);
  od = __builtin_amdgcn_mfma_f32_32x32x16_bf16(pa1, PKV(l1, h1), od, 0, 0, 0);
  od = __builtin_amdgcn_mfma_f32_32x32x16_bf16(pa2, PKV(l2, h2), od, 0, 0, 0);
  od = __builtin_amdgcn_mfma_f32_32x32x16_bf16(pa3, PKV(l3, h3), od, 0, 0, 0);
#undef PKV
}
__device__ __forceinline__ void pv_d0(f32x16* o, int vb, bf16x8 pa0, bf16x8 pa1, bf16x8 pa2, bf16x8 pa3) {
  pv_one<0>(o[0], vb, pa0, pa1, pa2, pa3); pv_one<1>(o[1], vb, pa0, pa1, pa2, pa3); pv_one<2>(o[2], vb, pa0, pa1, pa2, pa3); pv_one<3>(o[3], vb, pa0, pa1, pa2, pa3);
}
__device__ __forceinline__ void attn_body(const bf16* __restrict__ Qb, const bf16* __restrict__ Kn, const bf16* __restrict__ Kr, const bf16* __restrict__ Vh, bf16* __restrict__ Ob, int seq, char* lds) {
  constexpr int LDQ = 3072, LDK = 4096, LDR = 64, LDO = 2048;
  const int tid = threadIdx.x, wid = tid >> 6, lane = tid & 63, r32 = lane & 31, hi = lane >> 5;
  char* V_lds = lds; char* K_lds = lds + 2 * SHM_V;
  float* ws = (float*)(lds + 2 * SHM_V + 2 * SHM_K) + wid * 64; float* li_l = ws; float* al_l = ws + 32;
  float m_reg = -1e30f, l_reg = 0; f32x16 o[4] = {}; bf16x8 qr[8];
  char* qL = lds + SHM_QR + wid * 4096 + lane * 16;
  const bf16* Qw = Qb + (unsigned)((wid * QBLK + r32) * LDQ + hi * 8);
#pragma unroll
  for (int d0 = 0; d0 < 8; ++d0) qr[d0] = *reinterpret_cast<const bf16x8*>(Qw + d0 * 16);
#pragma unroll
  for (int d0 = 8; d0 < 12; ++d0) *reinterpret_cast<bf16x8*>(qL + (d0 - 8) * 1024) = *reinterpret_cast<const bf16x8*>(Qw + d0 * 16);
  const int sr = tid >> 4, sc = (tid & 15) * 8, vst0 = v_st(sr, sc), vst1 = v_st(32 + sr, sc);
  const int rr = tid >> 3, rc = (tid & 7) * 8;
  const unsigned o_s0 = (unsigned)(sr * LDK + sc), o_s1 = (unsigned)((32 + sr) * LDK + sc), o_r = (unsigned)(rr * LDR + rc);
  int kb[4];
#pragma unroll
  for (int q = 0; q < 4; ++q) kb[q] = KSWZ(r32, q * 32 + hi * 16);
  const int vb0 = (int)(uintptr_t)V_lds + v_rd_base(lane);
  struct { bf16x8 vs0, vs1, ks0, ks1, kr0; } sr_[SDEPTH];
#define SLOAD(i, k0) do { const bf16* Vt = Vh + (size_t)(k0) * LDK; const bf16* Kt = Kn + (size_t)(k0) * LDK; const bf16* Rt = Kr + (size_t)(k0) * LDR; \
    sr_[i].vs0 = *(const bf16x8*)(Vt + o_s0); sr_[i].vs1 = *(const bf16x8*)(Vt + o_s1); sr_[i].ks0 = *(const bf16x8*)(Kt + o_s0); sr_[i].ks1 = *(const bf16x8*)(Kt + o_s1); \
    sr_[i].kr0 = *(const bf16x8*)(Rt + o_r); } while (0)
#define SWRITE(b, i) do { *(bf16x8*)(V_lds + (b) * SHM_V + vst0) = sr_[i].vs0; *(bf16x8*)(V_lds + (b) * SHM_V + vst1) = sr_[i].vs1; const int kc = sc * 2;               \
    *(bf16x8*)(K_lds + (b) * SHM_K + KSWZ(sr, kc)) = sr_[i].ks0; *(bf16x8*)(K_lds + (b) * SHM_K + KSWZ(32 + sr, kc)) = sr_[i].ks1;                       \
    *(bf16x8*)(K_lds + (b) * SHM_K + KSWZ(rr, 256 + rc * 2)) = sr_[i].kr0; } while (0)
#define SWAIT() do { if constexpr (SDEPTH == 2) asm volatile("s_waitcnt vmcnt(5)" ::: "memory"); else asm volatile("s_waitcnt vmcnt(0)" ::: "memory"); } while (0)
#define RESC(a) do { if (__any((a) < 1.f)) { if (hi == 0) al_l[r32] = (a); asm volatile("s_waitcnt lgkmcnt(0)" ::: "memory"); \
    _Pragma("unroll") for (int d = 0; d < 4; ++d) _Pragma("unroll") for (int r = 0; r < 16; ++r) o[d][r] *= al_l[crow(r, hi)]; } } while (0)
  f32x16 pA0, pA1, pB0, pB1; float mnA, mnB, alA, alB; bf16x8 pa0, pa1, pa2, pa3; const int NT = seq / KVBLK;
  constexpr int SE = 0, SO = SDEPTH - 1;
  SLOAD(SE, 0); asm volatile("s_waitcnt vmcnt(0)" ::: "memory"); SWRITE(0, SE); __syncthreads();
  qkt(pA0, pA1, K_lds, qr, qL, kb); partialSM(pA0, pA1, m_reg, mnA, alA);
  SLOAD(SO, KVBLK); if constexpr (SDEPTH == 2) { if (2 < NT) SLOAD(SE, 2 * KVBLK); }
  SWAIT(); SWRITE(1, SO); __syncthreads();
  for (int j = 1; j + 1 < NT; j += 2) {
    SBAR(); qkt(pB0, pB1, K_lds + SHM_K, qr, qL, kb);
    finishSM(pA0, pA1, alA, l_reg, pa0, pa1, pa2, pa3); SBAR();
    SLOAD(SO, (j + SDEPTH) * KVBLK); SBAR();
    pv_d0(o, vb0, pa0, pa1, pa2, pa3); partialSM(pB0, pB1, m_reg, mnB, alB);
    __syncthreads(); SWAIT(); SWRITE(0, SE);
    RESC(alB); __syncthreads();
    SBAR(); qkt(pA0, pA1, K_lds, qr, qL, kb);
    finishSM(pB0, pB1, alB, l_reg, pa0, pa1, pa2, pa3); SBAR();
    if (SDEPTH == 1 || j + 3 < NT) SLOAD(SE, (j + 1 + SDEPTH) * KVBLK); SBAR();
    pv_d0(o, vb0 + SHM_V, pa0, pa1, pa2, pa3); partialSM(pA0, pA1, m_reg, mnA, alA);
    __syncthreads(); SWAIT(); SWRITE(1, SO);
    RESC(alA); __syncthreads();
  }
  SBAR(); qkt(pB0, pB1, K_lds + SHM_K, qr, qL, kb);
  finishSM(pA0, pA1, alA, l_reg, pa0, pa1, pa2, pa3); SBAR();
  pv_d0(o, vb0, pa0, pa1, pa2, pa3); partialSM(pB0, pB1, m_reg, mnB, alB);
  __syncthreads(); RESC(alB);
  finishSM(pB0, pB1, alB, l_reg, pa0, pa1, pa2, pa3); SBAR();
  pv_d0(o, vb0 + SHM_V, pa0, pa1, pa2, pa3);
  if (hi == 0) li_l[r32] = l_reg; asm volatile("s_waitcnt lgkmcnt(0)" ::: "memory");
  float rli[16];
#pragma unroll
  for (int r = 0; r < 16; ++r) rli[r] = __builtin_amdgcn_rcpf(li_l[crow(r, hi)]);
  bf16* Ow = Ob + (size_t)(wid * QBLK) * LDO;
#pragma unroll
  for (int r = 0; r < 16; ++r) { const int orow = crow(r, hi);
#pragma unroll
    for (int d0 = 0; d0 < 4; ++d0) Ow[(unsigned)(orow * LDO + d0 * 32 + r32)] = (bf16)(pk2(o[d0][r] * rli[r], 0.f) & 0xffffu); }
#undef SLOAD
#undef SWRITE
#undef SWAIT
#undef RESC
}
}
__device__ __forceinline__ void p6_attention(Frame& F) {
    const bf16* Q = WSP(bf16, WS_Q); const bf16* KV = WSP(bf16, WS_KV); const bf16* KR = WSP(bf16, WS_KROPE); bf16* O = WSP(bf16, WS_O);
    const int cslot = (int)((blockIdx.x >> 3) % 3u);
    if (cslot == 0) convert_late(F);
    const int nun = NB * NH * (SEQ / 256);
    for (int i = 0; ; ++i) {
        int bh, qb;
        if (F.G == 256) { if (i >= 2) break; const int x = blockIdx.x & 7, j = blockIdx.x >> 3; bh = (i * 8 + x) * 2 + (j >> 4); qb = j & 15; }
        else { const int L = i * F.G + (int)blockIdx.x; if (L >= nun) break; bh = L >> 4; qb = L & 15; }
        const int b = bh >> 4, h = bh & 15;
        if (i == 1 && cslot == 1) convert_late(F);
        __syncthreads();
        att::attn_body(Q + ((size_t)b * LT + qb * 256) * QW + h * 192, KV + (size_t)b * LT * KVW + h * 256, KR + (size_t)b * LT * 64, KV + (size_t)b * LT * KVW + h * 256 + 128,
                       O + ((size_t)b * SEQ + qb * 256) * DM + h * 128, LT, (char*)F.ldsg);
    }
    __syncthreads();
    if (cslot == 2) convert_late(F);
}

namespace hy {
typedef float cpx __attribute__((ext_vector_type(2)));
__device__ __forceinline__ cpx cmul(cpx a, cpx b) { return (cpx){a.x * b.x - a.y * b.y, a.x * b.y + a.y * b.x}; }
__device__ __forceinline__ cpx cmulc(cpx a, cpx b) { return (cpx){a.x * b.x + a.y * b.y, a.y * b.x - a.x * b.y}; }
__device__ __forceinline__ float f_mul(float a, float b) { float r; asm("v_mul_f32 %0, %1, %2" : "=v"(r) : "v"(a), "v"(b)); return r; }
__device__ __forceinline__ float f_fma(float a, float b, float c) { float r; asm("v_fma_f32 %0, %1, %2, %3" : "=v"(r) : "v"(a), "v"(b), "v"(c)); return r; }
__device__ __forceinline__ float f_fms(float a, float b, float c) { float r; asm("v_fma_f32 %0, %1, %2, -%3" : "=v"(r) : "v"(a), "v"(b), "v"(c)); return r; }
__device__ __forceinline__ cpx cmul_s(cpx a, cpx b) { const float t = f_mul(a.y, b.y), u = f_mul(a.y, b.x); return (cpx){f_fms(a.x, b.x, t), f_fma(a.x, b.y, u)}; }
__device__ __forceinline__ cpx cmulc_s(cpx a, cpx b) { const float t = f_mul(a.y, b.y), u = f_mul(a.x, b.y); return (cpx){f_fma(a.x, b.x, t), f_fms(a.y, b.x, u)}; }
__device__ __forceinline__ cpx cadd(cpx a, cpx b) { return a + b; }
__device__ __forceinline__ cpx csub(cpx a, cpx b) { return a - b; }
template <int S> __device__ __forceinline__ cpx mul_i(cpx a) { return S < 0 ? (cpx){a.y, -a.x} : (cpx){-a.y, a.x}; }
template <int S> __device__ __forceinline__ void dft4(cpx& x0, cpx& x1, cpx& x2, cpx& x3) {
    const cpx t0 = cadd(x0, x2), t1 = csub(x0, x2), t2 = cadd(x1, x3), t3 = mul_i<S>(csub(x1, x3));
    x0 = cadd(t0, t2); x2 = csub(t0, t2); x1 = cadd(t1, t3); x3 = csub(t1, t3);
}
template <int S> __device__ __forceinline__ cpx tw16(cpx a, int m) {
    constexpr float C1 = 0.9238795325112867f, S1 = 0.3826834323650898f, R = 0.7071067811865476f;
    cpx w;
    switch (m) { case 0: return a; case 1: w = (cpx){C1, -S1}; break; case 2: w = (cpx){R, -R}; break; case 3: w = (cpx){S1, -C1}; break; case 4: w = (cpx){0.f, -1.f}; break; case 6: w = (cpx){-R, -R}; break; default: w = (cpx){-C1, S1}; break; }
    if (S > 0) w.y = -w.y;
    return cmul(a, w);
}
template <int S> __device__ __forceinline__ void dft16(cpx (&v)[16]) {
#pragma unroll
    for (int a = 0; a < 4; ++a) { dft4<S>(v[a], v[a + 4], v[a + 8], v[a + 12]);
#pragma unroll
        for (int d = 1; d < 4; ++d) v[a + 4 * d] = tw16<S>(v[a + 4 * d], a * d); }
#pragma unroll
    for (int d = 0; d < 4; ++d) dft4<S>(v[4 * d], v[4 * d + 1], v[4 * d + 2], v[4 * d + 3]);
}
__device__ __forceinline__ constexpr int SL(int k) { return 4 * (k & 3) + (k >> 2); }
template <int S> __device__ __forceinline__ void dft16p(cpx (&v)[16]) {
#pragma unroll
    for (int a = 0; a < 4; ++a) { dft4<S>(v[4 * a], v[4 * a + 1], v[4 * a + 2], v[4 * a + 3]);
#pragma unroll
        for (int d = 1; d < 4; ++d) v[4 * a + d] = tw16<S>(v[4 * a + d], a * d); }
#pragma unroll
    for (int d = 0; d < 4; ++d) dft4<S>(v[d], v[4 + d], v[8 + d], v[12 + d]);
}
__device__ __forceinline__ int PI(int i) { return i + (i >> 4); }
typedef LAS cpx* lbuf;
typedef const LAS cpx* ltab;
__device__ __forceinline__ cpx tw_lookup(ltab T, int m) { return cmul(T[64 + (m >> 6)], T[m & 63]); }
__device__ __forceinline__ void tw_powers(cpx b, cpx (&p)[16]) {
    p[0] = (cpx){1.f, 0.f}; p[1] = b; p[2] = cmul(b, b); p[3] = cmul(p[2], b); p[4] = cmul(p[2], p[2]); p[5] = cmul(p[4], b); p[6] = cmul(p[4], p[2]); p[7] = cmul(p[4], p[3]); p[8] = cmul(p[4], p[4]);
    p[9] = cmul(p[8], b); p[10] = cmul(p[8], p[2]); p[11] = cmul(p[8], p[3]); p[12] = cmul(p[8], p[4]); p[13] = cmul(p[8], p[5]); p[14] = cmul(p[8], p[6]); p[15] = cmul(p[8], p[7]);
}
struct Addr { int a1, a2, a3; };
__device__ __forceinline__ void fwd12(lbuf buf, Addr A, const cpx (&pw1)[16], cpx b2) {
    cpx v[16], pw2[16];
    { lbuf b = buf + A.a1;
#pragma unroll
      for (int n = 0; n < 16; ++n) v[n] = b[n * 272];
      dft16<-1>(v);
#pragma unroll
      for (int k = 0; k < 16; ++k) b[k * 272] = k ? cmul_s(v[SL(k)], pw1[k]) : v[SL(k)]; }
    __syncthreads();
    { lbuf b = buf + A.a2;
#pragma unroll
      for (int n = 0; n < 16; ++n) v[n] = b[n * 17];
      tw_powers(b2, pw2);
      dft16<-1>(v);
#pragma unroll
      for (int k = 0; k < 16; ++k) b[k * 17] = k ? cmul(v[SL(k)], pw2[k]) : v[SL(k)]; }
    __syncthreads();
}
__device__ __forceinline__ void inv21(lbuf buf, Addr A, const cpx (&pw1)[16], cpx b2) {
    cpx v[16], pw2[16];
    { lbuf b = buf + A.a2; tw_powers(b2, pw2);
#pragma unroll
      for (int k = 0; k < 16; ++k) { const cpx x = b[k * 17]; v[k] = k ? cmulc(x, pw2[k]) : x; }
      dft16<1>(v);
#pragma unroll
      for (int n = 0; n < 16; ++n) b[n * 17] = v[SL(n)]; }
    __syncthreads();
    { lbuf b = buf + A.a1;
#pragma unroll
      for (int k = 0; k < 16; ++k) { const cpx x = b[k * 272]; v[k] = k ? cmulc_s(x, pw1[k]) : x; }
      dft16<1>(v);
#pragma unroll
      for (int n = 0; n < 16; ++n) b[n * 272] = v[SL(n)]; }
    __syncthreads();
}
}

__device__ __forceinline__ void p14_hyena_conv(Frame& F) {
    const int lane = opq(F.tid) & 63;
    using namespace hy;
    lbuf bufX = (lbuf)F.lds; lbuf bufW = (lbuf)(F.lds + 69632);
    LAS float* red = (LAS float*)(F.lds + 139264);
    LAS cpx* tab = (LAS cpx*)(F.lds + 139264 + 64);
    const float* HF = WSP(float, WS_HF);
    const bf16* U = WSP(bf16, WS_U); bf16* ZT = WSP(bf16, WS_ZT);
    const float* b3 = arg_in(22); const float* cw = arg_in(15); const float* cb = arg_in(16); const float* skip = arg_in(24);
    __syncthreads();
    if (F.tid < 256) { const f32x2* twg = WSP(f32x2, WS_TW); const int q = F.tid >> 6, i = F.tid & 63; tab[F.tid] = twg[(q >> 1) * 4096 + ((q & 1) ? 64 * i : i)]; }
    __syncthreads();
    const int t0_ = F.tid, e = t0_ >> 8, j = t0_ & 255;
    cpx pw1[16];
    tw_powers(tw_lookup(tab, j), pw1); const cpx b2 = tw_lookup(tab, 16 * (j & 15));
    Addr A; A.a1 = j + (j >> 4); A.a2 = (j >> 4) * 272 + (j & 15); A.a3 = j * 17;
    const int k1 = j >> 4, k2 = j & 15; const bool special = (e == 0 && j == 0);
    const int ap = e ? (15 - k1) * 272 + (15 - k2) * 17 : (k1 ? (16 - k1) * 272 + (15 - k2) * 17 : (k2 ? (16 - k2) * 17 : 1));
    lbuf bx = bufX + e * 4352; lbuf bw = bufW + e * 4352;
#define HY_ISSUE(T, raw) do { const int ch = (T) * DM + d; \
        _Pragma("unroll") for (int b = 0; b < 2; ++b) { const bf16* pr = U + (size_t)ch * MX + b * SEQ + n0; raw.m[b] = *(const v4u*)pr; raw.l[b] = t > 0 ? pr[-1] : (bf16)0; raw.r[b] = t < 511 ? pr[8] : (bf16)0; } } while (0)
#define HY_CONV(T, raw, dst) do { const int ch = (T) * DM + d; const float w0 = cw[ch], w1 = cw[3 * DM + ch], w2 = cw[6 * DM + ch], bs = cb[ch]; \
        _Pragma("unroll") for (int b = 0; b < 2; ++b) { const v4u m = raw.m[b]; \
            const float p[10] = {bf1(raw.l[b]), bf_lo(m.x), bf_hi(m.x), bf_lo(m.y), bf_hi(m.y), bf_lo(m.z), bf_hi(m.z), bf_lo(m.w), bf_hi(m.w), bf1(raw.r[b])}; \
            _Pragma("unroll") for (int i = 0; i < 8; ++i) { const float uu = w0 * p[i] + w1 * p[i + 1] + w2 * p[i + 2] + bs; if (b == 0) dst[i].x = uu; else dst[i].y = uu; } } } while (0)
    struct Raw { v4u m[2]; bf16 l[2], r[2]; };
#define HY_TW8() cpx tw8[8]; { const cpx th = tab[192 + (t >> 3)]; _Pragma("unroll") for (int i = 0; i < 8; ++i) tw8[i] = cmul(th, tab[128 + 8 * (t & 7) + i]); }
#pragma unroll 1
    for (int d = F.vcu; d < DM; d += F.G) {
        const float sk0 = skip[d], sk1 = skip[DM + d];
        float rs0 = 0.f, rs1 = 0.f; cpx vv[8];
#pragma unroll 1
        for (int c = 0; c < 3; ++c) {
            int t = F.tid; asm volatile("" : "+v"(t));
            const int n0 = 8 * t, p0 = n0 + (t >> 1);
            lbuf bb = c ? bx : bw;
            if (c == 0) {
                __syncthreads();
                const float* h00 = HF + (size_t)d * SEQ + n0; const float* h10 = h00 + (size_t)2048 * SEQ; const float* h01 = h00 + (size_t)4096 * SEQ; const float* h11 = h01 + (size_t)2048 * SEQ;
                const f32x4 a00 = *(const f32x4*)h00, b00 = *(const f32x4*)(h00 + 4), a10 = *(const f32x4*)h10, b10 = *(const f32x4*)(h10 + 4);
                const f32x4 a01 = *(const f32x4*)h01, b01 = *(const f32x4*)(h01 + 4), a11 = *(const f32x4*)h11, b11 = *(const f32x4*)(h11 + 4);
                const float bb00 = b3[d], bb01 = b3[2048 + d], bb10 = b3[4096 + d], bb11 = b3[6144 + d];
                const float adel = 3.0701134573253944f + (float)d * ((15.350567286626972f - 3.0701134573253944f) / 2047.0f);
                float ss0 = 0.f, ss1 = 0.f; HY_TW8();
#pragma unroll
                for (int i = 0; i < 8; ++i) { const int n = n0 + i; const float df = __expf(-((float)n * (1.0f / 4096.0f)) * adel), db = __expf(-((float)(4096 - n) * (1.0f / 4096.0f)) * adel);
                    const float f00 = (i < 4 ? a00[i & 3] : b00[i & 3]) + bb00, f10 = (i < 4 ? a10[i & 3] : b10[i & 3]) + bb10, f01 = (i < 4 ? a01[i & 3] : b01[i & 3]) + bb01, f11 = (i < 4 ? a11[i & 3] : b11[i & 3]) + bb11;
                    const float a0 = f00 * df, a1 = f10 * df;
                    const float c0 = n ? f01 * db : 0.f, c1 = n ? f11 * db : 0.f;
                    ss0 += a0 * a0 + c0 * c0; ss1 += a1 * a1 + c1 * c1;
                    bufW[p0 + i] = (cpx){a0 + c0, a1 + c1};
                    bufW[4352 + p0 + i] = cmul((cpx){a0 - c0, a1 - c1}, tw8[i]); }
                ss0 = wave_sum(ss0); ss1 = wave_sum(ss1);
                if (lane == 0) { red[F.wave * 2] = ss0; red[F.wave * 2 + 1] = ss1; }
            } else if (c == 1) {
                Raw rv; HY_ISSUE(0, rv); HY_CONV(0, rv, vv); HY_TW8();
#pragma unroll
                for (int i = 0; i < 8; ++i) { bufX[p0 + i] = vv[i]; bufX[4352 + p0 + i] = cmul(vv[i], tw8[i]); }
            }
            __syncthreads();
            if (c == 0) {
#pragma unroll
                for (int w = 0; w < 8; ++w) { rs0 += red[w * 2]; rs1 += red[w * 2 + 1]; }
                rs0 = (1.0f / sqrtf(rs0 + EPS)) * (1.0f / 8192.0f); rs1 = (1.0f / sqrtf(rs1 + EPS)) * (1.0f / 8192.0f);
            }
            fwd12(bb, A, pw1, b2);
            cpx v[16];
            { lbuf q = bb + A.a3;
#pragma unroll
              for (int n = 0; n < 16; ++n) v[n] = q[n]; }
            dft16<-1>(v);
            if (c == 0) {
                lbuf q = bb + A.a3;
#pragma unroll
                for (int k = 0; k < 16; ++k) q[k] = v[SL(k)];
            } else {
                const float hs = 0.5f * (c == 1 ? rs0 : rs1); const bool o1 = c == 2;
                { lbuf bo = bw + A.a3; lbuf bp = bw + ap;
#pragma unroll
                  for (int k3 = 0; k3 < 16; ++k3) {
                    const cpx wf = bo[k3]; const cpx wp = (k3 == 0) ? bw[special ? ap - 1 : ap + 15] : bp[15 - k3];
                    const cpx K = o1 ? (cpx){(wf.y + wp.y) * hs, -(wf.x - wp.x) * hs} : (cpx){(wf.x + wp.x) * hs, (wf.y - wp.y) * hs};
                    v[SL(k3)] = cmul(v[SL(k3)], K); } }
                dft16p<1>(v);
                { lbuf q = bb + A.a3;
#pragma unroll
                  for (int n = 0; n < 16; ++n) q[n] = v[n]; }
                __syncthreads();
                inv21(bb, A, pw1, b2);
                if (c == 1) {
                    Raw r1; HY_ISSUE(1, r1); cpx x1c[8]; HY_CONV(1, r1, x1c); HY_TW8();
#pragma unroll
                    for (int i = 0; i < 8; ++i) { const cpx ye = bufX[p0 + i], yo = bufX[4352 + p0 + i]; const cpx y = cadd(ye, cmulc(yo, tw8[i]));
                        vv[i] = (cpx){x1c[i].x * (y.x + sk0 * vv[i].x), x1c[i].y * (y.y + sk0 * vv[i].y)};
                        bufX[p0 + i] = vv[i]; bufX[4352 + p0 + i] = cmul(vv[i], tw8[i]); }
                } else {
                    Raw r2; HY_ISSUE(2, r2); cpx x2c[8]; HY_CONV(2, r2, x2c); HY_TW8();
                    unsigned ob0[4], ob1[4];
#pragma unroll
                    for (int i = 0; i < 8; i += 2) { float z0[2], z1[2];
#pragma unroll
                        for (int q = 0; q < 2; ++q) { const cpx ye = bufX[p0 + i + q], yo = bufX[4352 + p0 + i + q]; const cpx y = cadd(ye, cmulc(yo, tw8[i + q]));
                            z0[q] = x2c[i + q].x * (y.x + sk1 * vv[i + q].x); z1[q] = x2c[i + q].y * (y.y + sk1 * vv[i + q].y); }
                        ob0[i >> 1] = pk2(z0[0], z0[1]); ob1[i >> 1] = pk2(z1[0], z1[1]); }
                    *(v4u*)(ZT + (size_t)d * MX + n0) = (v4u){ob0[0], ob0[1], ob0[2], ob0[3]};
                    *(v4u*)(ZT + (size_t)d * MX + SEQ + n0) = (v4u){ob1[0], ob1[1], ob1[2], ob1[3]};
                }
            }
        }
    }
    __syncthreads();
#undef HY_ISSUE
#undef HY_CONV
#undef HY_TW8
}

#ifndef MK_SINGLE
#define MK_SINGLE 1
#endif
struct Args { const float* in[30]; float* out; unsigned char* ws; int ph_lo, ph_hi; };
__global__ void __launch_bounds__(NWAVES * 64, 2) mk_fwd(Args args) {
    extern __shared__ __attribute__((aligned(16))) unsigned char lds[];
    Frame F;
    F.lds = (LAS unsigned char*)lds; F.ldsg = lds;
    F.tid = threadIdx.x; F.wave = __builtin_amdgcn_readfirstlane(F.tid >> 6);
    F.G = gridDim.x; { const int bx = blockIdx.x; F.vcu = (F.G % 8 == 0) ? (bx % 8) * (F.G / 8) + bx / 8 : bx; }
    F.out = args.out; F.ws = args.ws;
    volatile LAS unsigned* MISC = (volatile LAS unsigned*)(F.lds + MISC_OFF);
    if (F.tid < 32) MISC[F.tid] = 0u;
    __syncthreads();
    unsigned* ctl = (unsigned*)(F.ws + WS_CTL);
    XcdBarrier bar; bar.bar = ctl + CW_BAR; bar.x = 0; bar.st = nullptr;
    if (MK_SINGLE) bar = xcd_barrier_post(ctl + CW_BAR, MISC + 8);
    const int lo = args.ph_lo, hi = args.ph_hi;
#ifndef PH_MASK
#define PH_MASK 0x1fffff
#endif
#ifndef PROBE_DUP
#define PROBE_DUP 0
#endif
#define IN(k) (((PH_MASK >> (k)) & 1) && lo <= (k) && (k) < hi)
#define REP(k) for (int rep_ = 0; rep_ < (((PROBE_DUP >> (k)) & 1) ? 2 : 1); ++rep_)
#ifndef PROBE_XBAR
#define PROBE_XBAR 0
#endif
#define SEAM(k) do { if (MK_SINGLE && IN(k) && IN((k) + 1)) { xcd_barrier(bar); if (PROBE_XBAR) xcd_barrier(bar); } } while (0)
    using namespace pg8;
    const bf16_t* Hb = WSP(bf16_t, WS_H);
    float* mod = WSP(float, WS_MOD);

    if (IN(0)) REP(0) { p0_prologue(F); } SEAM(0);
    if (IN(1)) REP(1) { p1_norm0(F); } SEAM(1);
    if (IN(2)) REP(2) {
        Gemm g{Hb, WSP(bf16_t, WS_WIN), MT, INPAD, DM}; StaticOrder S; S.init(MT, INPAD, F.G, (int)blockIdx.x);
        EpiF32Plain E{WSP(float, WS_PROJ), INPAD, 0x7fffffff};
        gemm_phase<EpiF32Plain, StaticOrder, true, true>(F.lds, g, S, E);
        {
            __syncthreads();
            Gemm g2{WSP(bf16_t, WS_W3S), WSP(bf16_t, WS_A2S), 8192, 4096, 256}; HfOrder S2{F.G, (int)blockIdx.x, 136};
            EpiF32Plain E2{WSP(float, WS_HF), 4096, 15};
            gemm_phase<EpiF32Plain, HfOrder, true, true>(F.lds, g2, S2, E2);
        }
    } SEAM(2);
    if (IN(3)) REP(3) { p3_latent(F); } SEAM(3);
    if (IN(4)) REP(4) {
        { Gemm g{WSP(bf16_t, WS_CQN), WSP(bf16_t, WS_WUQ), MT, QW, QRANK}; StaticOrder S; S.init(MT, QW, F.G, (int)blockIdx.x);
          EpiQRope E{WSP(bf16_t, WS_Q), WSP(float, WS_CS)};
          gemm_phase<EpiQRope, StaticOrder, true, true>(F.lds, g, S, E); }
        __syncthreads();
        { Gemm g{WSP(bf16_t, WS_CKVN), WSP(bf16_t, WS_WUKV), MT, KVW, KVRANK}; StaticOrder S; S.init(MT, KVW, F.G, (int)(F.G - 1 - blockIdx.x));
          EpiBf16Plain E{WSP(bf16_t, WS_KV), KVW, 0x7fffffff};
          gemm_phase<EpiBf16Plain, StaticOrder, true, true>(F.lds, g, S, E); }
    } SEAM(4);
    if (IN(5)) REP(5) { p6_attention(F); } SEAM(5);
    if (IN(6)) REP(6) {
        Gemm g{WSP(bf16_t, WS_O), WSP(bf16_t, WS_WO), MX, DM, DM}; StaticOrder S; S.init(MX, DM, F.G, (int)blockIdx.x);
        EpiResid E{arg_in(0), WSP(float, WS_X1), mod + 2 * DM, 6 * DM};
        gemm_phase<EpiResid, StaticOrder, true, true>(F.lds, g, S, E);
    } SEAM(6);
#define MOE_PHASES(layer, pb) \
    if (IN(pb)) REP(pb) { p8_norm_router(F, layer); } SEAM(pb); \
    if (IN((pb) + 1)) REP((pb) + 1) { p9_select_gather(F); } SEAM((pb) + 1); \
    if (IN((pb) + 2)) REP((pb) + 2) {     \
        Gemm g{WSP(bf16_t, WS_XG), WSP(bf16_t, WS_WGU) + (size_t)(layer) * NE * 2048 * DM, MROWS, 2048, DM}; MoeOrder S{F.G, (int)blockIdx.x}; \
        EpiSwiGLU E{WSP(bf16_t, WS_ACT)}; \
        gemm_phase<EpiSwiGLU, MoeOrder, true, true>(F.lds, g, S, E); \
    } SEAM((pb) + 2); \
    if (IN((pb) + 3)) REP((pb) + 3) {     \
        Gemm g{WSP(bf16_t, WS_ACT), WSP(bf16_t, WS_WD) + (size_t)(layer) * NE * 2048 * FFD, MROWS, 2048, FFD}; MoeOrder S{F.G, (int)blockIdx.x}; \
        EpiBf16Plain E{WSP(bf16_t, WS_Y), DM, 7}; \
        gemm_phase<EpiBf16Plain, MoeOrder, true, true>(F.lds, g, S, E); \
    } SEAM((pb) + 3);
    MOE_PHASES(0, 7)
    if (IN(11)) REP(11) { p12_combine_norm<false>(F, 0); } SEAM(11);
    if (IN(12)) REP(12) {
        Gemm g{WSP(bf16_t, WS_HYWIN), Hb, 3 * DM, MX, DM}; StaticOrder S; S.init(3 * DM, MX, F.G, (int)blockIdx.x);
        EpiBf16Plain E{WSP(bf16_t, WS_U), MX, 0x7fffffff};
        gemm_phase<EpiBf16Plain, StaticOrder, true, true>(F.lds, g, S, E);
    } SEAM(12);
    if (IN(13)) REP(13) { p14_hyena_conv(F); } SEAM(13);
    if (IN(14)) REP(14) { p15_transpose(F); } SEAM(14);
    if (IN(15)) REP(15) {
        Gemm g{WSP(bf16_t, WS_Z), WSP(bf16_t, WS_HYWOUT), MX, DM, DM}; StaticOrder S; S.init(MX, DM, F.G, (int)blockIdx.x);
        EpiResid E{WSP(float, WS_X1), WSP(float, WS_X1), mod + 3 * 6 * DM + 2 * DM, 6 * DM};
        gemm_phase<EpiResid, StaticOrder, true, true>(F.lds, g, S, E);
    } SEAM(15);
    MOE_PHASES(1, 16)
    if (IN(20)) REP(20) { p12_combine_norm<true>(F, 1); }
#undef MOE_PHASES
#undef IN
#undef SEAM
}

extern "C" void kernel_launch(void* const* d_in, const int* in_sizes, int n_in, void* d_out, int out_size, void* d_ws, size_t ws_size, hipStream_t stream) {
    static int grid = 0;
    if (grid == 0) {
        if (n_in != 30 || out_size != MX * DM || ws_size < WS_END) { fprintf(stderr, "kernel_launch: shape/workspace mismatch: n_in %d out %d ws %zu (need %zu)\n", n_in, out_size, ws_size, (size_t)WS_END); grid = -1; return; }
        int dev = 0, cus = 0, per_cu = 0;
        if (hipGetDevice(&dev) != hipSuccess || hipDeviceGetAttribute(&cus, hipDeviceAttributeMultiprocessorCount, dev) != hipSuccess) { grid = -1; return; }
        if (hipFuncSetAttribute((const void*)mk_fwd, hipFuncAttributeMaxDynamicSharedMemorySize, LDS_BYTES) != hipSuccess) { fprintf(stderr, "kernel_launch: hipFuncSetAttribute failed\n"); grid = -1; return; }
        if (hipOccupancyMaxActiveBlocksPerMultiprocessor(&per_cu, (const void*)mk_fwd, NWAVES * 64, LDS_BYTES) != hipSuccess || per_cu < 1) { fprintf(stderr, "kernel_launch: occupancy query says %d blocks per CU\n", per_cu); }
        (void)hipGetLastError();
        grid = cus;
    }
    if (grid < 0) return;
    if (hipMemsetAsync((char*)d_ws + WS_CTL, 0, CTL_ZERO_BYTES, stream) != hipSuccess) return;
    Args a{};
    for (int i = 0; i < 30; ++i) a.in[i] = (const float*)d_in[i];
    a.out = (float*)d_out; a.ws = (unsigned char*)d_ws;
#if MK_SINGLE
    a.ph_lo = 0; a.ph_hi = NPHASE;
    hipLaunchKernelGGL(mk_fwd, dim3(grid), dim3(NWAVES * 64), LDS_BYTES, stream, a);
#else
    for (int p = 0; p < NPHASE; ++p) { a.ph_lo = p; a.ph_hi = p + 1; hipLaunchKernelGGL(mk_fwd, dim3(grid), dim3(NWAVES * 64), LDS_BYTES, stream, a); }
#endif
    const hipError_t le = hipPeekAtLastError();
    if (le != hipSuccess) fprintf(stderr, "kernel_launch: launch failed: %s\n", hipGetErrorName(le));
}
```

Baseline: 1.986 ms.

## Fuse MoE token gather into gate/up GEMM loads and add nontemporal memory hints

The expert gate/up GEMM can now read selected token rows straight from the normalized activations, using per-row offsets precomputed into LDS. When the grid is 256 this skips the separate gather copy into a staging buffer. Nontemporal loads and stores are added to several streaming accesses: the Hyena filter output, residual base reads, the final output and the modulation weights. The Hyena filter embedding is also restructured to share its cos/sin features through LDS. The risks are extra LDS and scalar overhead from indirect row addressing in the GEMM pipeline, and coupling of the gather path to a specific grid size.

New measurement: 1.894 ms. -4.6%, faster.

```diff
diff --git a/kernel.hip b/kernel.hip
--- a/kernel.hip
+++ b/kernel.hip
@@ -14,7 +14,7 @@
 __host__ __device__ __forceinline__ int perm32(int rho) { const int n = rho >> 4, i = rho & 15; return 8 * (i >> 2) + 4 * n + (i & 3); }
 
 struct Unit { int pm, pn; };
-struct Gemm { const bf16_t* A; const bf16_t* Bt; int M, N, K; };
+struct Gemm { const bf16_t* A; const bf16_t* Bt; int M, N, K; const int* rowidx; };
 
 struct StaticOrder {
     int nM, nN, nwg, G, c;
@@ -33,7 +33,7 @@
 typedef float f32x2 __attribute__((ext_vector_type(2)));
 struct EpiF32Plain {
     static constexpr bool PERM = false, AFTER_DRAIN = false;
-    float* C; int ldc; int pn_mask;
+    float* C; int ldc; int pn_mask; bool nt;
     __device__ __forceinline__ void operator()(const f32x4 (&acc)[2][2][4][2], const Unit& u, int wr, int wc, int fr, int fq) const {
         const int row0 = u.pm * BM + wr * 64 + fr, col0 = (u.pn & pn_mask) * BM + wc * 32 + 4 * fq;
 #pragma unroll
@@ -43,7 +43,7 @@
 #pragma unroll
                 for (int bj = 0; bj < 2; ++bj)
 #pragma unroll
-                    for (int n = 0; n < 2; ++n) *(f32x4*)(rowp + bj * HALF + n * 16) = acc[ai][bj][m][n]; }
+                    for (int n = 0; n < 2; ++n) { if (nt) __builtin_nontemporal_store(acc[ai][bj][m][n], (f32x4*)(rowp + bj * HALF + n * 16)); else *(f32x4*)(rowp + bj * HALF + n * 16) = acc[ai][bj][m][n]; } }
     }
 };
 struct EpiBf16Plain {
@@ -83,7 +83,7 @@
 };
 struct EpiResid {
     static constexpr bool PERM = false, AFTER_DRAIN = false;
-    const float* base; float* out; const float* gate; int gstride;
+    const float* base; float* out; const float* gate; int gstride; bool ntbase;
     __device__ __forceinline__ void operator()(const f32x4 (&acc)[2][2][4][2], const Unit& u, int wr, int wc, int fr, int fq) const {
         const int row0 = u.pm * BM + wr * 64 + fr, col0 = u.pn * BM + wc * 32 + 4 * fq; const float* gp = gate + (size_t)(u.pm >> 4) * gstride + col0;
         f32x4 gv[2][2];
@@ -98,7 +98,7 @@
 #pragma unroll
                 for (int bj = 0; bj < 2; ++bj)
 #pragma unroll
-                    for (int n = 0; n < 2; ++n) { const f32x4 bs = *(const f32x4*)(base + off + bj * HALF + n * 16); *(f32x4*)(out + off + bj * HALF + n * 16) = bs + gv[bj][n] * acc[ai][bj][m][n]; }
+                    for (int n = 0; n < 2; ++n) { const f32x4 bs = ntbase ? __builtin_nontemporal_load((const f32x4*)(base + off + bj * HALF + n * 16)) : *(const f32x4*)(base + off + bj * HALF + n * 16); *(f32x4*)(out + off + bj * HALF + n * 16) = bs + gv[bj][n] * acc[ai][bj][m][n]; }
                 asm volatile("" ::: "memory"); }
     }
 };
@@ -140,7 +140,7 @@
     __device__ __forceinline__ void done(const Unit&) const {}
 };
 
-template <class Epi, class Sched, bool ALIGN_EPI = false, bool SP2 = false>
+template <class Epi, class Sched, bool ALIGN_EPI = false, bool SP2 = false, bool GATHER = false  >
 __device__ __forceinline__ void gemm_phase(PG8_LAS unsigned char* lds, const Gemm g, const Sched& S, const Epi& E) {
     const int tid = threadIdx.x, wid = __builtin_amdgcn_readfirstlane(tid >> 6), lane = tid & 63, wr = wid >> 2, wc = wid & 3, fr = lane & 15, fq = lane >> 4;
     const int K = g.K, nt = K / BK;
@@ -148,6 +148,23 @@
 #pragma unroll
     for (int i = 0; i < 2; ++i) { int R, C; stage_rc(tid * 16 + i * 8192, R, C); const int Rb = Epi::PERM ? ((R & ~31) + perm32(R & 31)) : R;
         voffA[i] = (unsigned)(R * K + C) * 2u; voffB[i] = (unsigned)(Rb * K + C) * 2u; }
+    unsigned gC[2][2] = {{0u, 0u}, {0u, 0u}}, gN[2][2] = {{0u, 0u}, {0u, 0u}}, g2[2][2] = {{0u, 0u}, {0u, 0u}};
+    PG8_LAS unsigned* gl = (PG8_LAS unsigned*)(lds + STAGE_BYTES);
+    if constexpr (GATHER) { static_assert(SP2, "GATHER is written for the SP2 loop");
+        Unit u2;
+#pragma unroll
+        for (int q = 0; q < 2; ++q) if (S.next(q, u2)) {
+#pragma unroll
+            for (int h = 0; h < 2; ++h)
+#pragma unroll
+                for (int i = 0; i < 2; ++i) { int R, C; stage_rc(tid * 16 + i * 8192, R, C); const unsigned row = (unsigned)g.rowidx[u2.pm * BM + h * HALF + R]; gl[((q * 2 + h) * 2 + i) * 512 + tid] = (row * (unsigned)K + (unsigned)C) * 2u; } }
+        asm volatile("s_waitcnt vmcnt(0) lgkmcnt(0)" ::: "memory");
+#pragma unroll
+        for (int h = 0; h < 2; ++h)
+#pragma unroll
+            for (int i = 0; i < 2; ++i) gC[h][i] = gl[((0 * 2 + h) * 2 + i) * 512 + tid];
+    }
+#define PG8_STA(b, h, base, offs2) do { if constexpr (GATHER) { PG8_STAGE(PG8_SA(b, h), base, offs2[h]); } else { PG8_STAGE(PG8_SA(b, h), (base) + (h) * hstep, voffA); } } while (0)
     const size_t kstep = (size_t)(BK * 2);
     const size_t hstep = (size_t)HALF * K * 2;
     const size_t tstep = 2 * hstep;
@@ -177,53 +194,63 @@
 #pragma unroll
                 for (int n = 0; n < 2; ++n) acc[a][b][m][n] = (f32x4){0.f, 0.f, 0.f, 0.f};
     bf16x8 At[4][2], B0[2][2], B1[2][2];
-    const char* cA = (const char*)g.A + (size_t)cur.pm * tstep; const char* cB = (const char*)g.Bt + (size_t)cur.pn * tstep;
+    const char* cA = (const char*)g.A + (GATHER ? (size_t)0 : (size_t)cur.pm * tstep); const char* cB = (const char*)g.Bt + (size_t)cur.pn * tstep;
     S.a_ready(cur);
     if constexpr (SP2) {
-        PG8_STAGE(PG8_SB(0, 0), cB, voffB); PG8_STAGE(PG8_SB(0, 1), cB + hstep, voffB); PG8_STAGE(PG8_SA(0, 0), cA, voffA); PG8_STAGE(PG8_SA(0, 1), cA + hstep, voffA);
+        PG8_STAGE(PG8_SB(0, 0), cB, voffB); PG8_STAGE(PG8_SB(0, 1), cB + hstep, voffB); PG8_STA(0, 0, cA, gC); PG8_STA(0, 1, cA, gC);
         if (wr == 1) PG8_BAR;
         PG8_WAIT_V(2); PG8_BAR;
-        PG8_STAGE(PG8_SB(1, 0), cB + kstep, voffB); PG8_STAGE(PG8_SA(1, 0), cA + kstep, voffA); PG8_STAGE(PG8_SB(1, 1), cB + hstep + kstep, voffB);
+        PG8_STAGE(PG8_SB(1, 0), cB + kstep, voffB); PG8_STA(1, 0, cA + kstep, gC); PG8_STAGE(PG8_SB(1, 1), cB + hstep + kstep, voffB);
         PG8_WAIT_V(6); PG8_BAR;
     } else {
-        PG8_STAGE(PG8_SB(0, 0), cB, voffB); PG8_STAGE(PG8_SA(0, 0), cA, voffA); PG8_STAGE(PG8_SB(0, 1), cB + hstep, voffB); PG8_STAGE(PG8_SA(0, 1), cA + hstep, voffA);
+        PG8_STAGE(PG8_SB(0, 0), cB, voffB); PG8_STA(0, 0, cA, gC); PG8_STAGE(PG8_SB(0, 1), cB + hstep, voffB); PG8_STA(0, 1, cA, gC);
         if (wr == 1) PG8_BAR;
         PG8_WAIT_V(4); PG8_BAR;
-        PG8_STAGE(PG8_SB(1, 0), cB + kstep, voffB); PG8_STAGE(PG8_SA(1, 0), cA + kstep, voffA); PG8_STAGE(PG8_SB(1, 1), cB + hstep + kstep, voffB);
+        PG8_STAGE(PG8_SB(1, 0), cB + kstep, voffB); PG8_STA(1, 0, cA + kstep, gC); PG8_STAGE(PG8_SB(1, 1), cB + hstep + kstep, voffB);
         PG8_WAIT_V(6); PG8_BAR;
     }
     for (;;) {
         const bool has_next = S.next(ui + 1, nxt);
-        const char* nA = has_next ? (const char*)g.A + (size_t)nxt.pm * tstep : cA; const char* nB = has_next ? (const char*)g.Bt + (size_t)nxt.pn * tstep : cB;
+        const char* nA = (has_next && !GATHER) ? (const char*)g.A + (size_t)nxt.pm * tstep : cA; const char* nB = has_next ? (const char*)g.Bt + (size_t)nxt.pn * tstep : cB;
+        if constexpr (GATHER) {
+#pragma unroll
+            for (int h = 0; h < 2; ++h)
+#pragma unroll
+                for (int i = 0; i < 2; ++i) gN[h][i] = has_next ? gl[(((ui + 1) * 2 + h) * 2 + i) * 512 + tid] : gC[h][i]; }
         for (int t = 0; t < nt; t += 2) {
             const bool last = (t == nt - 2);
             const char* a1 = cA + (size_t)(t + 1) * kstep;
             const char* a2 = last ? nA : cA + (size_t)(t + 2) * kstep; const char* b2 = last ? nB : cB + (size_t)(t + 2) * kstep;
             const char* a3 = a2 + kstep; const char* b3 = b2 + kstep;
             if (last && has_next) S.a_ready(nxt);
+            if constexpr (GATHER) {
+#pragma unroll
+                for (int h = 0; h < 2; ++h)
+#pragma unroll
+                    for (int i = 0; i < 2; ++i) g2[h][i] = last ? gN[h][i] : gC[h][i]; }
             if constexpr (SP2) {
-            PG8_LDB(B0, 0, 0); PG8_LDB(B1, 0, 1); PG8_SCHED; PG8_LDA(At, 0, 0); PG8_STAGE(PG8_SA(1, 1), a1 + hstep, voffA);
+            PG8_LDB(B0, 0, 0); PG8_LDB(B1, 0, 1); PG8_SCHED; PG8_LDA(At, 0, 0); PG8_STA(1, 1, a1, gC);
             PG8_WAIT_V(8); PG8_WAIT_L(0); PG8_BAR; PG8_MMA(0, 0, At, B0); PG8_MMA(0, 1, At, B1); PG8_BAR; PG8_SCHED;
-            PG8_LDA(At, 0, 1); PG8_STAGE(PG8_SB(0, 0), b2, voffB); PG8_STAGE(PG8_SB(0, 1), b2 + hstep, voffB); PG8_STAGE(PG8_SA(0, 0), a2, voffA);
+            PG8_LDA(At, 0, 1); PG8_STAGE(PG8_SB(0, 0), b2, voffB); PG8_STAGE(PG8_SB(0, 1), b2 + hstep, voffB); PG8_STA(0, 0, a2, g2);
             PG8_WAIT_V(8); PG8_WAIT_L(0); PG8_BAR; PG8_MMA(1, 0, At, B0); PG8_MMA(1, 1, At, B1); PG8_BAR; PG8_SCHED;
-            PG8_LDB(B0, 1, 0); PG8_LDB(B1, 1, 1); PG8_SCHED; PG8_LDA(At, 1, 0); PG8_STAGE(PG8_SA(0, 1), a2 + hstep, voffA);
+            PG8_LDB(B0, 1, 0); PG8_LDB(B1, 1, 1); PG8_SCHED; PG8_LDA(At, 1, 0); PG8_STA(0, 1, a2, g2);
             PG8_WAIT_V(8); PG8_WAIT_L(0); PG8_BAR; PG8_MMA(0, 0, At, B0); PG8_MMA(0, 1, At, B1); PG8_BAR; PG8_SCHED;
-            PG8_LDA(At, 1, 1); PG8_STAGE(PG8_SB(1, 0), b3, voffB); PG8_STAGE(PG8_SB(1, 1), b3 + hstep, voffB); PG8_STAGE(PG8_SA(1, 0), a3, voffA);
+            PG8_LDA(At, 1, 1); PG8_STAGE(PG8_SB(1, 0), b3, voffB); PG8_STAGE(PG8_SB(1, 1), b3 + hstep, voffB); PG8_STA(1, 0, a3, g2);
             PG8_WAIT_V(8); PG8_WAIT_L(0); PG8_BAR; PG8_MMA(1, 0, At, B0); PG8_MMA(1, 1, At, B1); PG8_BAR; PG8_SCHED;
             } else {
-            PG8_LDB(B0, 0, 0); PG8_SCHED; PG8_LDA(At, 0, 0); PG8_STAGE(PG8_SA(1, 1), a1 + hstep, voffA);
+            PG8_LDB(B0, 0, 0); PG8_SCHED; PG8_LDA(At, 0, 0); PG8_STA(1, 1, a1, gC);
             PG8_WAIT_L(8); PG8_BAR; PG8_WAIT_L(0); PG8_MMA(0, 0, At, B0); PG8_BAR; PG8_SCHED;
             PG8_LDB(B1, 0, 1); PG8_STAGE(PG8_SB(0, 0), b2, voffB);
             PG8_BAR; PG8_WAIT_L(0); PG8_MMA(0, 1, At, B1); PG8_BAR;
-            PG8_LDA(At, 0, 1); PG8_STAGE(PG8_SA(0, 0), a2, voffA);
+            PG8_LDA(At, 0, 1); PG8_STA(0, 0, a2, g2);
             PG8_BAR; PG8_WAIT_L(0); PG8_MMA(1, 0, At, B0); PG8_BAR; PG8_SCHED;
             PG8_STAGE(PG8_SB(0, 1), b2 + hstep, voffB);
             PG8_WAIT_V(6); PG8_BAR; PG8_MMA(1, 1, At, B1); PG8_BAR;
-            PG8_LDB(B0, 1, 0); PG8_SCHED; PG8_LDA(At, 1, 0); PG8_STAGE(PG8_SA(0, 1), a2 + hstep, voffA);
+            PG8_LDB(B0, 1, 0); PG8_SCHED; PG8_LDA(At, 1, 0); PG8_STA(0, 1, a2, g2);
             PG8_WAIT_L(8); PG8_BAR; PG8_WAIT_L(0); PG8_MMA(0, 0, At, B0); PG8_BAR; PG8_SCHED;
             PG8_LDB(B1, 1, 1); PG8_STAGE(PG8_SB(1, 0), b3, voffB);
             PG8_BAR; PG8_WAIT_L(0); PG8_MMA(0, 1, At, B1); PG8_BAR;
-            PG8_LDA(At, 1, 1); PG8_STAGE(PG8_SA(1, 0), a3, voffA);
+            PG8_LDA(At, 1, 1); PG8_STA(1, 0, a3, g2);
             PG8_BAR; PG8_WAIT_L(0); PG8_MMA(1, 0, At, B0); PG8_BAR; PG8_SCHED;
             PG8_STAGE(PG8_SB(1, 1), b3 + hstep, voffB);
             PG8_WAIT_V(6); PG8_BAR; PG8_MMA(1, 1, At, B1); PG8_BAR;
@@ -241,6 +268,11 @@
 #pragma unroll
                     for (int n = 0; n < 2; ++n) acc[a][b][m][n] = (f32x4){0.f, 0.f, 0.f, 0.f};
         cur = nxt; cA = nA; cB = nB; ++ui;
+        if constexpr (GATHER) {
+#pragma unroll
+            for (int h = 0; h < 2; ++h)
+#pragma unroll
+                for (int i = 0; i < 2; ++i) gC[h][i] = gN[h][i]; }
         if constexpr (ALIGN_EPI) { if (wr == 1) PG8_BAR; }
     }
     PG8_WAIT_V(0);
@@ -250,6 +282,7 @@
 #undef PG8_SA
 #undef PG8_SB
 #undef PG8_STAGE
+#undef PG8_STA
 #undef PG8_LDA
 #undef PG8_LDB
 #undef PG8_MMA
@@ -365,7 +398,7 @@
 constexpr size_t MiB = 1u << 20;
 constexpr size_t WS_CTL = 0, CTL_ZERO_BYTES = 1 * MiB;
 constexpr size_t WS_MOD = 64 * 1024;
-constexpr size_t WS_CS = 1 * MiB, WS_A2S = 2 * MiB  , WS_A2RS = 4 * MiB  , WS_W3S = 58 * MiB  , WS_TW = 6 * MiB  , WS_AFF = 7 * MiB  , WS_TOK = 7 * MiB + 512 * 1024  ;
+constexpr size_t WS_CS = 1 * MiB, WS_A2S = 2 * MiB  , WS_A2RS = 4 * MiB  , WS_W3S = 58 * MiB  , WS_TW = 6 * MiB  , WS_SELROW = 6 * MiB + 128 * 1024  , WS_AFF = 7 * MiB  , WS_TOK = 7 * MiB + 512 * 1024  ;
 constexpr size_t WS_WIN = 8 * MiB, WS_WUQ = 12 * MiB, WS_WUKV = 15 * MiB, WS_WO = 17 * MiB, WS_HYWOUT = 25 * MiB, WS_HYWIN = 33 * MiB;
 constexpr size_t WS_WGU = 64 * MiB  , WS_WD = 320 * MiB  ;
 constexpr size_t WS_H = 448 * MiB  , WS_PROJ = 482 * MiB  , WS_CQN = 516 * MiB, WS_CKVN = 525 * MiB, WS_KROPE = 530 * MiB;
@@ -452,7 +485,7 @@
 #pragma unroll
     for (int jj = 0; jj < 8; ++jj) { const int n = (lane >> 3) + 8 * jj; const LAS float* s = scr + (8 * c) * 65 + n;
         v4u o; o.x = pk2(s[0 * 65], s[1 * 65]); o.y = pk2(s[2 * 65], s[3 * 65]); o.z = pk2(s[4 * 65], s[5 * 65]); o.w = pk2(s[6 * 65], s[7 * 65]);
-        *(v4u*)(d.dst + (size_t)n * d.K + 8 * c) = o; }
+        __builtin_nontemporal_store(o, (v4u*)(d.dst + (size_t)n * d.K + 8 * c)); }
     LDS_WAIT(); asm volatile("" ::: "memory");
 }
 __device__ __forceinline__ void convert_late(Frame& F) {
@@ -496,7 +529,7 @@
             f32x4 a0 = {0.f, 0.f, 0.f, 0.f}, a1 = a0, a2 = a0;
             if (kg < 21) {
 #pragma unroll 8
-                for (int k = kg; k < DM; k += 21) { const f32x4 w = *(const f32x4*)(W + (size_t)k * (6 * DM)); a0 += sv[k] * w; a1 += sv[DM + k] * w; a2 += sv[2 * DM + k] * w; }
+                for (int k = kg; k < DM; k += 21) { const f32x4 w = __builtin_nontemporal_load((const f32x4*)(W + (size_t)k * (6 * DM))); a0 += sv[k] * w; a1 += sv[DM + k] * w; a2 += sv[2 * DM + k] * w; }
                 LAS float* pp = part + kg * 288 + q * 4;
                 *(LAS f32x4*)pp = a0; *(LAS f32x4*)(pp + 96) = a1; *(LAS f32x4*)(pp + 192) = a2;
             }
@@ -519,12 +552,15 @@
         for (int un = F.vcu; un < SEQ / 8; un += F.G) {
             const int l = un * 8 + lp;
             const float t = (float)l / (float)SEQ, w = 6.283185307179586f * (float)l / (float)SEQ;
-            float pre = b1[j] + t * w1[j];
-#pragma unroll
-            for (int i = 0; i < 16; ++i) { const float band = 1e-4f + (float)i * ((15.0f - 1e-4f) / 15.0f); const float ang = w * band;
-                pre += cosf(ang) * w1[(1 + i) * 64 + j] - sinf(ang) * w1[(17 + i) * 64 + j]; }
+            LAS float* zs = h1s + 512;
+            __syncthreads();
+            if (j < 32) { const int i = j & 15; const float band = 1e-4f + (float)i * ((15.0f - 1e-4f) / 15.0f); const float ang = w * band; zs[lp * 36 + 1 + j] = j < 16 ? cosf(ang) : -sinf(ang); }
+            if (j == 32) zs[lp * 36] = t;
+            __syncthreads();
+            float pre = b1[j];
+#pragma unroll
+            for (int i = 0; i < 33; ++i) pre += zs[lp * 36 + i] * w1[i * 64 + j];
             const float f = fr[j];
-            __syncthreads();
             h1s[lp * 64 + j] = sinf(f * pre);
             __syncthreads();
             float p2 = b2[j];
@@ -574,7 +610,7 @@
         const float* mr = mod + (size_t)(lat ? b : 2) * 6 * DM;
         f32x4 v[8]; float s = 0.f;
 #pragma unroll
-        for (int j = 0; j < 8; ++j) { v[j] = *(const f32x4*)(xr + 4 * (64 * j + lane)); s += (v[j][0] * v[j][0] + v[j][1] * v[j][1]) + (v[j][2] * v[j][2] + v[j][3] * v[j][3]); }
+        for (int j = 0; j < 8; ++j) { v[j] = __builtin_nontemporal_load((const f32x4*)(xr + 4 * (64 * j + lane))); s += (v[j][0] * v[j][0] + v[j][1] * v[j][1]) + (v[j][2] * v[j][2] + v[j][3] * v[j][3]); }
         const float rstd = 1.0f / sqrtf(wave_sum(s) * (1.0f / DM) + EPS);
         norm_store(v, rstd, ng, mr, mr + DM, H + (size_t)row * DM, lane);
     }
@@ -690,7 +726,8 @@
         for (int i = 0; i < 8; ++i) if (slotv[i] >= 0) sel[slotv[i]] = 8 * F.tid + i;
         if (part == 0) { int* tr = tok + (size_t)be * SEQ + 8 * F.tid; *(int4*)tr = make_int4(slotv[0], slotv[1], slotv[2], slotv[3]); *(int4*)(tr + 4) = make_int4(slotv[4], slotv[5], slotv[6], slotv[7]); }
         __syncthreads();
-        { v4u rr[8][4];
+        if (part == 0) WSP(int, WS_SELROW)[e * 1024 + b * CAP + F.tid] = b * SEQ + sel[F.tid];
+        if (F.G != 256) { v4u rr[8][4];
 #pragma unroll
         for (int i = 0; i < 8; ++i) { const int sl = part * 64 + F.wave * 8 + i; const int t = sel[sl];
             const v4u* src = (const v4u*)(H + ((size_t)b * SEQ + t) * DM) + lane;
@@ -727,7 +764,7 @@
         const float rstd = 1.0f / sqrtf(wave_sum(s2) * (1.0f / DM) + EPS);
         if constexpr (FINAL) {
 #pragma unroll
-            for (int j = 0; j < 8; ++j) { const int c = 4 * (64 * j + lane); *(f32x4*)(F.out + (size_t)row * DM + c) = v[j] * rstd * *(const f32x4*)(gfin + c); }
+            for (int j = 0; j < 8; ++j) { const int c = 4 * (64 * j + lane); __builtin_nontemporal_store(v[j] * rstd * *(const f32x4*)(gfin + c), (f32x4*)(F.out + (size_t)row * DM + c)); }
         } else {
 #pragma unroll
             for (int j = 0; j < 8; ++j) *(f32x4*)(xr + 4 * (64 * j + lane)) = v[j];
@@ -1050,8 +1087,10 @@
             if (c == 0) {
                 __syncthreads();
                 const float* h00 = HF + (size_t)d * SEQ + n0; const float* h10 = h00 + (size_t)2048 * SEQ; const float* h01 = h00 + (size_t)4096 * SEQ; const float* h11 = h01 + (size_t)2048 * SEQ;
-                const f32x4 a00 = *(const f32x4*)h00, b00 = *(const f32x4*)(h00 + 4), a10 = *(const f32x4*)h10, b10 = *(const f32x4*)(h10 + 4);
-                const f32x4 a01 = *(const f32x4*)h01, b01 = *(const f32x4*)(h01 + 4), a11 = *(const f32x4*)h11, b11 = *(const f32x4*)(h11 + 4);
+                #define NTL(p) __builtin_nontemporal_load((const f32x4*)(p))
+                const f32x4 a00 = NTL(h00), b00 = NTL(h00 + 4), a10 = NTL(h10), b10 = NTL(h10 + 4);
+                const f32x4 a01 = NTL(h01), b01 = NTL(h01 + 4), a11 = NTL(h11), b11 = NTL(h11 + 4);
+#undef NTL
                 const float bb00 = b3[d], bb01 = b3[2048 + d], bb10 = b3[4096 + d], bb11 = b3[6144 + d];
                 const float adel = 3.0701134573253944f + (float)d * ((15.350567286626972f - 3.0701134573253944f) / 2047.0f);
                 float ss0 = 0.f, ss1 = 0.f; HY_TW8();
@@ -1165,12 +1204,12 @@
     if (IN(1)) REP(1) { p1_norm0(F); } SEAM(1);
     if (IN(2)) REP(2) {
         Gemm g{Hb, WSP(bf16_t, WS_WIN), MT, INPAD, DM}; StaticOrder S; S.init(MT, INPAD, F.G, (int)blockIdx.x);
-        EpiF32Plain E{WSP(float, WS_PROJ), INPAD, 0x7fffffff};
+        EpiF32Plain E{WSP(float, WS_PROJ), INPAD, 0x7fffffff, false};
         gemm_phase<EpiF32Plain, StaticOrder, true, true>(F.lds, g, S, E);
         {
             __syncthreads();
             Gemm g2{WSP(bf16_t, WS_W3S), WSP(bf16_t, WS_A2S), 8192, 4096, 256}; HfOrder S2{F.G, (int)blockIdx.x, 136};
-            EpiF32Plain E2{WSP(float, WS_HF), 4096, 15};
+            EpiF32Plain E2{WSP(float, WS_HF), 4096, 15, true};
             gemm_phase<EpiF32Plain, HfOrder, true, true>(F.lds, g2, S2, E2);
         }
     } SEAM(2);
@@ -1187,16 +1226,16 @@
     if (IN(5)) REP(5) { p6_attention(F); } SEAM(5);
     if (IN(6)) REP(6) {
         Gemm g{WSP(bf16_t, WS_O), WSP(bf16_t, WS_WO), MX, DM, DM}; StaticOrder S; S.init(MX, DM, F.G, (int)blockIdx.x);
-        EpiResid E{arg_in(0), WSP(float, WS_X1), mod + 2 * DM, 6 * DM};
+        EpiResid E{arg_in(0), WSP(float, WS_X1), mod + 2 * DM, 6 * DM, true};
         gemm_phase<EpiResid, StaticOrder, true, true>(F.lds, g, S, E);
     } SEAM(6);
 #define MOE_PHASES(layer, pb) \
     if (IN(pb)) REP(pb) { p8_norm_router(F, layer); } SEAM(pb); \
     if (IN((pb) + 1)) REP((pb) + 1) { p9_select_gather(F); } SEAM((pb) + 1); \
     if (IN((pb) + 2)) REP((pb) + 2) {     \
-        Gemm g{WSP(bf16_t, WS_XG), WSP(bf16_t, WS_WGU) + (size_t)(layer) * NE * 2048 * DM, MROWS, 2048, DM}; MoeOrder S{F.G, (int)blockIdx.x}; \
-        EpiSwiGLU E{WSP(bf16_t, WS_ACT)}; \
-        gemm_phase<EpiSwiGLU, MoeOrder, true, true>(F.lds, g, S, E); \
+        MoeOrder S{F.G, (int)blockIdx.x}; EpiSwiGLU E{WSP(bf16_t, WS_ACT)}; \
+        if (F.G == 256) { Gemm g{Hb, WSP(bf16_t, WS_WGU) + (size_t)(layer) * NE * 2048 * DM, MROWS, 2048, DM, WSP(int, WS_SELROW)}; gemm_phase<EpiSwiGLU, MoeOrder, true, true, true>(F.lds, g, S, E); }     \
+        else { Gemm g{WSP(bf16_t, WS_XG), WSP(bf16_t, WS_WGU) + (size_t)(layer) * NE * 2048 * DM, MROWS, 2048, DM}; gemm_phase<EpiSwiGLU, MoeOrder, true, true>(F.lds, g, S, E); } \
     } SEAM((pb) + 2); \
     if (IN((pb) + 3)) REP((pb) + 3) {     \
         Gemm g{WSP(bf16_t, WS_ACT), WSP(bf16_t, WS_WD) + (size_t)(layer) * NE * 2048 * FFD, MROWS, 2048, FFD}; MoeOrder S{F.G, (int)blockIdx.x}; \
@@ -1214,7 +1253,7 @@
     if (IN(14)) REP(14) { p15_transpose(F); } SEAM(14);
     if (IN(15)) REP(15) {
         Gemm g{WSP(bf16_t, WS_Z), WSP(bf16_t, WS_HYWOUT), MX, DM, DM}; StaticOrder S; S.init(MX, DM, F.G, (int)blockIdx.x);
-        EpiResid E{WSP(float, WS_X1), WSP(float, WS_X1), mod + 3 * 6 * DM + 2 * DM, 6 * DM};
+        EpiResid E{WSP(float, WS_X1), WSP(float, WS_X1), mod + 3 * 6 * DM + 2 * DM, 6 * DM, true};
         gemm_phase<EpiResid, StaticOrder, true, true>(F.lds, g, S, E);
     } SEAM(15);
     MOE_PHASES(1, 16)
```
